# Kernel tuning notes

Measured on AMD Instinct MI355X. Metric: run time of the kernel, lower is better.

Reference implementation:

```python
import math
import jax, jax.numpy as jnp
from jax import lax
import numpy as np


D_MODEL = 1024
BATCH = 4
SEQ = 8192
DEPTH = 4

MIX_WIDTH = 2 * D_MODEL
CONV_WIDTH = MIX_WIDTH // 2
CONV_K = 3
ATTN_HEAD_DIM = 64
ATTN_HEADS = (MIX_WIDTH - CONV_WIDTH) // ATTN_HEAD_DIM
ATTN_WIDTH = ATTN_HEADS * ATTN_HEAD_DIM
DILATED_PATTERNS = ((128, 1), (512, 4), (2048, 16))
ATTN_BLOCK = 128
REL_BUCKETS = 32
REL_MAX_DISTANCE = 2048
HGRN_HEADS = 16
HGRN_KEY_DIM = 128
HGRN_VAL_DIM = MIX_WIDTH // HGRN_HEADS
HGRN_CHUNK = 64
EPS = 1e-6
N_EVEN = (DEPTH + 1) // 2
N_ODD = DEPTH // 2
EVEN_SPLITS = (CONV_WIDTH, CONV_WIDTH, CONV_WIDTH, ATTN_WIDTH, ATTN_WIDTH, ATTN_WIDTH, MIX_WIDTH)
ODD_SPLITS = (HGRN_HEADS * HGRN_KEY_DIM, HGRN_HEADS * HGRN_KEY_DIM, HGRN_HEADS * HGRN_VAL_DIM, MIX_WIDTH)
EVEN_IN = sum(EVEN_SPLITS)
ODD_IN = sum(ODD_SPLITS)


def split_cols(t, sizes):
    idx = np.cumsum(sizes)[:-1].tolist()
    return jnp.split(t, idx, axis=-1)


def rms_norm(x, gain):
    xf = x.astype(jnp.float32)
    return xf * lax.rsqrt(jnp.mean(xf * xf, axis=-1, keepdims=True) + EPS) * gain.astype(jnp.float32)


def t5_bucket(distance):
    max_exact = REL_BUCKETS // 2
    scaled = jnp.log(jnp.maximum(distance, max_exact).astype(jnp.float32) / max_exact) / math.log(REL_MAX_DISTANCE / max_exact)
    large = jnp.minimum(max_exact + (scaled * (REL_BUCKETS - max_exact)).astype(jnp.int32), REL_BUCKETS - 1)
    return jnp.where(distance < max_exact, distance, large)


def dilated_window_attention(q, k, v, rel_bias, window, dilation):
    b, h, s, dh = q.shape
    blk = ATTN_BLOCK
    n_back = window // dilation
    assert n_back <= blk
    l_pad = -(-s // (dilation * blk)) * blk
    s_pad = l_pad * dilation
    nb = l_pad // blk

    def to_blocks(t):
        t = jnp.pad(t, ((0, 0), (0, 0), (0, s_pad - s), (0, 0)))
        t = t.reshape(b, h, l_pad, dilation, dh).transpose(0, 1, 3, 2, 4)
        return t.reshape(b, h, dilation, nb, blk, dh)

    def with_prev(t):
        prev = jnp.pad(t[:, :, :, :-1], ((0, 0), (0, 0), (0, 0), (1, 0), (0, 0), (0, 0)))
        return jnp.concatenate([prev, t], axis=4)

    qb = to_blocks(q)
    kk = with_prev(to_blocks(k))
    vv = with_prev(to_blocks(v))
    qi = jnp.arange(blk)[:, None]
    kj = jnp.arange(2 * blk)[None, :]
    delta = blk + qi - kj
    band = (delta >= 0) & (delta <= n_back)
    bucket = t5_bucket(jnp.maximum(delta, 0) * dilation)
    bias = rel_bias.astype(jnp.float32)[bucket].transpose(2, 0, 1)
    not_before_start = (jnp.arange(nb)[:, None, None] > 0) | (kj[None] >= blk)
    mask = band[None] & not_before_start
    logits = jnp.einsum('bhrnqd,bhrnkd->bhrnqk', qb, kk) + bias[None, :, None, None]
    logits = jnp.where(mask, logits, -jnp.inf)
    m = jnp.max(logits, axis=-1, keepdims=True)
    p = jnp.exp(logits - m)
    den = jnp.sum(p, axis=-1, keepdims=True)
    o = jnp.einsum('bhrnqk,bhrnkd->bhrnqd', p, vv) / den
    lse = (m + jnp.log(den))[..., 0]

    def from_blocks(t, tail):
        t = t.reshape((b, h, dilation, l_pad) + tail)
        t = jnp.moveaxis(t, 2, 3).reshape((b, h, s_pad) + tail)
        return t[:, :, :s]

    return from_blocks(o, (dh,)), from_blocks(lse, ())


def conv_attention_mixer(h, w_in, conv_w, q_gain, k_gain, rel_bias, w_out):
    b, s, _ = h.shape
    gate_b, gate_c, xa, q, k, v, z = split_cols(h @ w_in.astype(h.dtype), EVEN_SPLITS)
    u = gate_c * xa
    conv = lax.conv_general_dilated(u, conv_w[:, None, :].astype(u.dtype), window_strides=(1,),
                                    padding=((CONV_K - 1, 0),), dimension_numbers=('NWC', 'WIO', 'NWC'),
                                    feature_group_count=CONV_WIDTH)
    y_conv = gate_b * conv
    def heads(t, gain):
        return rms_norm(t.reshape(b, s, ATTN_HEADS, ATTN_HEAD_DIM), gain).transpose(0, 2, 1, 3)
    qh = heads(q, q_gain) * (ATTN_HEAD_DIM ** -0.5)
    kh = heads(k, k_gain)
    vh = v.astype(jnp.float32).reshape(b, s, ATTN_HEADS, ATTN_HEAD_DIM).transpose(0, 2, 1, 3)
    outs, lses = [], []
    for window, dilation in DILATED_PATTERNS:
        o_p, lse_p = dilated_window_attention(qh, kh, vh, rel_bias, window, dilation)
        outs.append(o_p)
        lses.append(lse_p)
    weights = jax.nn.softmax(jnp.stack(lses), axis=0)
    o = jnp.sum(weights[..., None] * jnp.stack(outs), axis=0)
    y_attn = o.transpose(0, 2, 1, 3).reshape(b, s, ATTN_WIDTH)
    y = jnp.concatenate([y_conv, y_attn.astype(y_conv.dtype)], axis=-1) * jax.nn.silu(z)
    return y @ w_out.astype(y.dtype)


def hgrn2_chunk_scan(q, k, v, log_f):
    b, h, s, dk = q.shape
    dv = v.shape[-1]
    c = HGRN_CHUNK
    nc = s // c

    def chunks(t):
        return t.reshape(b, h, nc, c, t.shape[-1]).transpose(2, 0, 1, 3, 4)

    causal = jnp.tril(jnp.ones((c, c), dtype=bool))

    def step(state, inp):
        qc, kc, vc, gc = inp
        gcum = jnp.cumsum(gc, axis=2)
        o_inter = jnp.einsum('bhtk,bhkv->bhtv', qc * jnp.exp(gcum), state)
        diff = gcum[:, :, :, None, :] - gcum[:, :, None, :, :]
        decay = jnp.exp(jnp.where(causal[:, :, None], diff, -jnp.inf))
        scores = jnp.einsum('bhtk,bhsk,bhtsk->bhts', qc, kc, decay)
        o_intra = jnp.einsum('bhts,bhsv->bhtv', scores, vc)
        g_last = gcum[:, :, -1:, :]
        new_state = state * jnp.exp(g_last[:, :, 0, :, None]) + jnp.einsum('bhsk,bhsv->bhkv', kc * jnp.exp(g_last - gcum), vc)
        return new_state, o_inter + o_intra

    state0 = jnp.zeros((b, h, dk, dv), jnp.float32)
    _, o = lax.scan(step, state0, (chunks(q), chunks(k), chunks(v), chunks(log_f)))
    return o.transpose(1, 2, 0, 3, 4).reshape(b, h, s, dv)


def hgrn2_mixer(h, w_in, lower_bound, o_gain, w_out):
    b, s, _ = h.shape
    q, f_pre, i, z = split_cols(h @ w_in.astype(h.dtype), ODD_SPLITS)
    f_pre = f_pre.astype(jnp.float32)
    lb = lower_bound
    log_f = jnp.logaddexp(jnp.log(lb), jnp.log1p(-lb) + jax.nn.log_sigmoid(f_pre))
    k = (1.0 - lb) * jax.nn.sigmoid(-f_pre)

    def heads(t, dim):
        return t.astype(jnp.float32).reshape(b, s, HGRN_HEADS, dim).transpose(0, 2, 1, 3)

    o = hgrn2_chunk_scan(heads(jax.nn.silu(q), HGRN_KEY_DIM), heads(k, HGRN_KEY_DIM),
                         heads(i, HGRN_VAL_DIM), heads(log_f, HGRN_KEY_DIM))
    o = rms_norm(o.transpose(0, 2, 1, 3), o_gain.reshape(HGRN_HEADS, HGRN_VAL_DIM)).reshape(b, s, MIX_WIDTH)
    y = o * jax.nn.silu(z)
    return y @ w_out.astype(y.dtype)


def setup_inputs(seed: int = 0) -> dict:
    key = jax.random.key(seed)
    ks = jax.random.split(key, 13)
    f32 = jnp.float32
    nrm = jax.random.normal
    return {
        'x': nrm(ks[0], (BATCH, SEQ, D_MODEL), f32),
        'ln_even': 1.0 + 0.1 * nrm(ks[1], (N_EVEN, D_MODEL), f32),
        'w_in_even': nrm(ks[2], (N_EVEN, D_MODEL, EVEN_IN), f32) * D_MODEL ** -0.5,
        'conv_w': nrm(ks[3], (N_EVEN, CONV_K, CONV_WIDTH), f32) * CONV_K ** -0.5,
        'q_gain': 1.0 + 0.1 * nrm(ks[4], (N_EVEN, ATTN_HEAD_DIM), f32),
        'k_gain': 1.0 + 0.1 * nrm(ks[5], (N_EVEN, ATTN_HEAD_DIM), f32),
        'w_out_even': nrm(ks[6], (N_EVEN, MIX_WIDTH, D_MODEL), f32) * MIX_WIDTH ** -0.5,
        'rel_bias': 0.5 * nrm(ks[7], (REL_BUCKETS, ATTN_HEADS), f32),
        'ln_odd': 1.0 + 0.1 * nrm(ks[8], (N_ODD, D_MODEL), f32),
        'w_in_odd': nrm(ks[9], (N_ODD, D_MODEL, ODD_IN), f32) * D_MODEL ** -0.5,
        'lower_bounds': 0.5 * nrm(ks[10], (N_ODD, HGRN_HEADS * HGRN_KEY_DIM), f32),
        'o_gain': 1.0 + 0.1 * nrm(ks[11], (N_ODD, MIX_WIDTH), f32),
        'w_out_odd': nrm(ks[12], (N_ODD, MIX_WIDTH, D_MODEL), f32) * MIX_WIDTH ** -0.5,
    }


def reference(x, ln_even, w_in_even, conv_w, q_gain, k_gain, w_out_even, rel_bias,
              ln_odd, w_in_odd, lower_bounds, o_gain, w_out_odd):
    lbs = jnp.cumsum(jax.nn.softmax(lower_bounds.astype(jnp.float32), axis=0), axis=0)
    lbs = lbs - lbs[0:1]
    for layer in range(DEPTH):
        j = layer // 2
        if layer % 2 == 0:
            hn = rms_norm(x, ln_even[j])
            delta = conv_attention_mixer(hn, w_in_even[j], conv_w[j], q_gain[j], k_gain[j], rel_bias, w_out_even[j])
        else:
            hn = rms_norm(x, ln_odd[j])
            delta = hgrn2_mixer(hn, w_in_odd[j], lbs[j], o_gain[j], w_out_odd[j])
        x = x + delta.astype(x.dtype)
    return x
```

## Files before the change

kernel.hip:

```cpp
#include <hip/hip_runtime.h>
#include <hip/hip_cooperative_groups.h>
#include <cstdio>
#include <cstdint>
namespace cg = cooperative_groups;
namespace pg8 {
#define PG8_LAS __attribute__((address_space(3)))
typedef unsigned short bf16_t;
typedef short bf16x8 __attribute__((ext_vector_type(8)));
typedef float f32x4 __attribute__((ext_vector_type(4)));
typedef unsigned u32x4 __attribute__((ext_vector_type(4)));
constexpr int BM = 256, BK = 64, HALF = 128, HTB = HALF * BK * 2  , STAGE_BYTES = 8 * HTB, NXCD = 8, WGM = 8;

__host__ __device__ __forceinline__ int lds_byte(int r, int c) { const int st = (r >> 4) * 2 + (c >> 5), rr = r & 15, cc = c & 31, ob = rr * 64 + cc * 2; return st * 1024 + (ob ^ (((ob >> 9) & 1) << 5)); }
__host__ __device__ __forceinline__ void stage_rc(int b, int& R, int& C) { const int st = b / 1024, sb = b % 1024, swz = sb ^ (((sb >> 9) & 1) << 5); R = (st >> 1) * 16 + swz / 64; C = (st & 1) * 32 + (swz % 64) / 2; }
__host__ __device__ __forceinline__ int perm32(int rho) { const int n = rho >> 4, i = rho & 15; return 8 * (i >> 2) + 4 * n + (i & 3); }

struct Unit { int pm, pn; };
struct Gemm { const bf16_t* A; const bf16_t* Bt; int M, N, K; };

struct StaticOrder {
    int nM, nN, nwg, G, c;
    __host__ __device__ void init(int M, int N, int G_, int c_) { nM = M / BM; nN = N / BM; nwg = nM * nN; G = G_; c = c_; }
    __host__ __device__ bool next(int i, Unit& u) const {
        const long L = (long)i * G + c; if (L >= nwg) return false;
        int wgid = (int)L; { const int q = nwg / NXCD, r = nwg % NXCD, xcd = wgid % NXCD, off = wgid / NXCD; wgid = (xcd < r ? xcd * (q + 1) : r * (q + 1) + (xcd - r) * q) + off; }
        const int nig = WGM * nN, gid = wgid / nig, fm = gid * WGM, gsz = (nM - fm) < WGM ? (nM - fm) : WGM;
        u.pm = fm + ((wgid % nig) % gsz); u.pn = (wgid % nig) / gsz; return true;
    }
    __device__ __forceinline__ void a_ready(const Unit&) const {}
    __device__ __forceinline__ void done(const Unit&) const {}
};

__device__ __forceinline__ unsigned cvt_pk_bf16(float lo, float hi) { unsigned r; asm volatile("v_cvt_pk_bf16_f32 %0, %1, %2" : "=v"(r) : "v"(lo), "v"(hi)); return r; }
template <class Epi, class Sched, bool ALIGN_EPI = false, bool SP2 = false>
__device__ __forceinline__ void gemm_phase(PG8_LAS unsigned char* lds, const Gemm g, const Sched& S, const Epi& E) {
    int tid_raw = threadIdx.x; asm volatile("" : "+v"(tid_raw)); const int tid = tid_raw, wid = __builtin_amdgcn_readfirstlane(tid >> 6), lane = tid & 63, wr = wid >> 2, wc = wid & 3, fr = lane & 15, fq = lane >> 4;
    const int K = g.K, nt = K / BK;
    unsigned voffA[2], voffB[2];
#pragma unroll
    for (int i = 0; i < 2; ++i) { int R, C; stage_rc(tid * 16 + i * 8192, R, C); const int Rb = Epi::PERM ? ((R & ~31) + perm32(R & 31)) : R;
        voffA[i] = (unsigned)(R * K + C) * 2u; voffB[i] = (unsigned)(Rb * K + C) * 2u; }
    const size_t kstep = (size_t)(BK * 2);
    const size_t hstep = (size_t)HALF * K * 2;
    const size_t tstep = 2 * hstep;
    const unsigned ldsw = (unsigned)wid * 1024u;
    const int aoff = lds_byte(wr * 64 + fr, fq * 8), boff = lds_byte(wc * 32 + fr, fq * 8);
#define PG8_SA(b, h) (((b) * 2 + (h)) * HTB)
#define PG8_SB(b, h) ((4 + (b) * 2 + (h)) * HTB)
#define PG8_STAGE(bufoff, gbase, voff) do { _Pragma("unroll") for (int _i = 0; _i < 2; ++_i) \
        __builtin_amdgcn_global_load_lds((const unsigned*)((const char*)(gbase) + (voff)[_i]), (PG8_LAS unsigned*)(lds + (bufoff) + ldsw + _i * 8192), 16, 0, 0); } while (0)
#define PG8_LDA(dst, b, h) do { _Pragma("unroll") for (int m = 0; m < 4; ++m) _Pragma("unroll") for (int k = 0; k < 2; ++k) dst[m][k] = *(const PG8_LAS bf16x8*)(lds + PG8_SA(b, h) + aoff + m * 2048 + k * 1024); } while (0)
#define PG8_LDB(dst, b, h) do { _Pragma("unroll") for (int n = 0; n < 2; ++n) _Pragma("unroll") for (int k = 0; k < 2; ++k) dst[n][k] = *(const PG8_LAS bf16x8*)(lds + PG8_SB(b, h) + boff + n * 2048 + k * 1024); } while (0)
#define PG8_MMA(ai, bj, At, Bt) do { __builtin_amdgcn_s_setprio(1); _Pragma("unroll") for (int m = 0; m < 4; ++m) _Pragma("unroll") for (int n = 0; n < 2; ++n) _Pragma("unroll") for (int k = 0; k < 2; ++k) \
        acc[ai][bj][m][n] = __builtin_amdgcn_mfma_f32_16x16x32_bf16(Bt[n][k], At[m][k], acc[ai][bj][m][n], 0, 0, 0); __builtin_amdgcn_s_setprio(0); } while (0)
#define PG8_WAIT_V(n) asm volatile("s_waitcnt vmcnt(" #n ")" ::: "memory")
#define PG8_WAIT_L(n) asm volatile("s_waitcnt lgkmcnt(" #n ")" ::: "memory")
#define PG8_BAR __builtin_amdgcn_s_barrier()
#define PG8_SCHED __builtin_amdgcn_sched_barrier(0)
    Unit cur, nxt; int ui = 0;
    if (!S.next(0, cur)) return;
    f32x4 acc[2][2][4][2];
#pragma unroll
    for (int a = 0; a < 2; ++a)
#pragma unroll
        for (int b = 0; b < 2; ++b)
#pragma unroll
            for (int m = 0; m < 4; ++m)
#pragma unroll
                for (int n = 0; n < 2; ++n) acc[a][b][m][n] = (f32x4){0.f, 0.f, 0.f, 0.f};
    bf16x8 At[4][2], B0[2][2], B1[2][2];
    const char* cA = (const char*)g.A + (size_t)cur.pm * tstep; const char* cB = (const char*)g.Bt + (size_t)cur.pn * tstep;
    S.a_ready(cur);
    if constexpr (SP2) {
        PG8_STAGE(PG8_SB(0, 0), cB, voffB); PG8_STAGE(PG8_SB(0, 1), cB + hstep, voffB); PG8_STAGE(PG8_SA(0, 0), cA, voffA); PG8_STAGE(PG8_SA(0, 1), cA + hstep, voffA);
        if (wr == 1) PG8_BAR;
        PG8_WAIT_V(2); PG8_BAR;
        PG8_STAGE(PG8_SB(1, 0), cB + kstep, voffB); PG8_STAGE(PG8_SA(1, 0), cA + kstep, voffA); PG8_STAGE(PG8_SB(1, 1), cB + hstep + kstep, voffB);
        PG8_WAIT_V(6); PG8_BAR;
    } else {
        PG8_STAGE(PG8_SB(0, 0), cB, voffB); PG8_STAGE(PG8_SA(0, 0), cA, voffA); PG8_STAGE(PG8_SB(0, 1), cB + hstep, voffB); PG8_STAGE(PG8_SA(0, 1), cA + hstep, voffA);
        if (wr == 1) PG8_BAR;
        PG8_WAIT_V(4); PG8_BAR;
        PG8_STAGE(PG8_SB(1, 0), cB + kstep, voffB); PG8_STAGE(PG8_SA(1, 0), cA + kstep, voffA); PG8_STAGE(PG8_SB(1, 1), cB + hstep + kstep, voffB);
        PG8_WAIT_V(6); PG8_BAR;
    }
    for (;;) {
        const bool has_next = S.next(ui + 1, nxt);
        const char* nA = has_next ? (const char*)g.A + (size_t)nxt.pm * tstep : cA; const char* nB = has_next ? (const char*)g.Bt + (size_t)nxt.pn * tstep : cB;
        for (int t = 0; t < nt; t += 2) {
            const bool last = (t == nt - 2);
            const char* a1 = cA + (size_t)(t + 1) * kstep;
            const char* a2 = last ? nA : cA + (size_t)(t + 2) * kstep; const char* b2 = last ? nB : cB + (size_t)(t + 2) * kstep;
            const char* a3 = a2 + kstep; const char* b3 = b2 + kstep;
            if (last && has_next) S.a_ready(nxt);
            if constexpr (SP2) {
            PG8_LDB(B0, 0, 0); PG8_LDB(B1, 0, 1); PG8_SCHED; PG8_LDA(At, 0, 0); PG8_STAGE(PG8_SA(1, 1), a1 + hstep, voffA);
            PG8_WAIT_V(8); PG8_WAIT_L(0); PG8_BAR; PG8_MMA(0, 0, At, B0); PG8_MMA(0, 1, At, B1); PG8_BAR; PG8_SCHED;
            PG8_LDA(At, 0, 1); PG8_STAGE(PG8_SB(0, 0), b2, voffB); PG8_STAGE(PG8_SB(0, 1), b2 + hstep, voffB); PG8_STAGE(PG8_SA(0, 0), a2, voffA);
            PG8_WAIT_V(8); PG8_WAIT_L(0); PG8_BAR; PG8_MMA(1, 0, At, B0); PG8_MMA(1, 1, At, B1); PG8_BAR; PG8_SCHED;
            PG8_LDB(B0, 1, 0); PG8_LDB(B1, 1, 1); PG8_SCHED; PG8_LDA(At, 1, 0); PG8_STAGE(PG8_SA(0, 1), a2 + hstep, voffA);
            PG8_WAIT_V(8); PG8_WAIT_L(0); PG8_BAR; PG8_MMA(0, 0, At, B0); PG8_MMA(0, 1, At, B1); PG8_BAR; PG8_SCHED;
            PG8_LDA(At, 1, 1); PG8_STAGE(PG8_SB(1, 0), b3, voffB); PG8_STAGE(PG8_SB(1, 1), b3 + hstep, voffB); PG8_STAGE(PG8_SA(1, 0), a3, voffA);
            PG8_WAIT_V(8); PG8_WAIT_L(0); PG8_BAR; PG8_MMA(1, 0, At, B0); PG8_MMA(1, 1, At, B1); PG8_BAR; PG8_SCHED;
            } else {
            PG8_LDB(B0, 0, 0); PG8_SCHED; PG8_LDA(At, 0, 0); PG8_STAGE(PG8_SA(1, 1), a1 + hstep, voffA);
            PG8_WAIT_L(8); PG8_BAR; PG8_WAIT_L(0); PG8_MMA(0, 0, At, B0); PG8_BAR; PG8_SCHED;
            PG8_LDB(B1, 0, 1); PG8_STAGE(PG8_SB(0, 0), b2, voffB);
            PG8_BAR; PG8_WAIT_L(0); PG8_MMA(0, 1, At, B1); PG8_BAR;
            PG8_LDA(At, 0, 1); PG8_STAGE(PG8_SA(0, 0), a2, voffA);
            PG8_BAR; PG8_WAIT_L(0); PG8_MMA(1, 0, At, B0); PG8_BAR; PG8_SCHED;
            PG8_STAGE(PG8_SB(0, 1), b2 + hstep, voffB);
            PG8_WAIT_V(6); PG8_BAR; PG8_MMA(1, 1, At, B1); PG8_BAR;
            PG8_LDB(B0, 1, 0); PG8_SCHED; PG8_LDA(At, 1, 0); PG8_STAGE(PG8_SA(0, 1), a2 + hstep, voffA);
            PG8_WAIT_L(8); PG8_BAR; PG8_WAIT_L(0); PG8_MMA(0, 0, At, B0); PG8_BAR; PG8_SCHED;
            PG8_LDB(B1, 1, 1); PG8_STAGE(PG8_SB(1, 0), b3, voffB);
            PG8_BAR; PG8_WAIT_L(0); PG8_MMA(0, 1, At, B1); PG8_BAR;
            PG8_LDA(At, 1, 1); PG8_STAGE(PG8_SA(1, 0), a3, voffA);
            PG8_BAR; PG8_WAIT_L(0); PG8_MMA(1, 0, At, B0); PG8_BAR; PG8_SCHED;
            PG8_STAGE(PG8_SB(1, 1), b3 + hstep, voffB);
            PG8_WAIT_V(6); PG8_BAR; PG8_MMA(1, 1, At, B1); PG8_BAR;
            }
        }
        if constexpr (ALIGN_EPI) { if (wr == 0) PG8_BAR; }
        if constexpr (!Epi::AFTER_DRAIN) { E(acc, cur, wr, wc, fr, fq); S.done(cur); }
        if (!has_next) break;
#pragma unroll
        for (int a = 0; a < 2; ++a)
#pragma unroll
            for (int b = 0; b < 2; ++b)
#pragma unroll
                for (int m = 0; m < 4; ++m)
#pragma unroll
                    for (int n = 0; n < 2; ++n) acc[a][b][m][n] = (f32x4){0.f, 0.f, 0.f, 0.f};
        cur = nxt; cA = nA; cB = nB; ++ui;
        if constexpr (ALIGN_EPI) { if (wr == 1) PG8_BAR; }
    }
    PG8_WAIT_V(0);
    if constexpr (!ALIGN_EPI) { if (wr == 0) PG8_BAR; }
    PG8_BAR;
    if constexpr (Epi::AFTER_DRAIN) { E.fused(acc, cur, wr, wc, fr, fq, lds, wid, lane); S.done(cur); }
#undef PG8_SA
#undef PG8_SB
#undef PG8_STAGE
#undef PG8_LDA
#undef PG8_LDB
#undef PG8_MMA
#undef PG8_WAIT_V
#undef PG8_WAIT_L
#undef PG8_BAR
#undef PG8_SCHED
}
}

constexpr int D = 1024, SEQ = 8192, NBATCH = 4, NTOK = NBATCH * SEQ, PW = 8192, MW = 2048;
constexpr float EPS = 1e-6f;
constexpr size_t MiB = 1u << 20;
constexpr size_t WS_WIN = 0, WS_WOUT = 16 * MiB, WS_MISC = 20 * MiB, WS_BAR = 23 * MiB, WS_PROJ = 24 * MiB;
constexpr int LDS_BYTES = 147456;
typedef unsigned short bf16;
typedef unsigned v4u __attribute__((ext_vector_type(4)));
typedef float f32x4 __attribute__((ext_vector_type(4)));
#define LAS __attribute__((address_space(3)))

__device__ __forceinline__ float bf2f(unsigned short b) { return __uint_as_float(((unsigned)b) << 16); }
__device__ __forceinline__ unsigned f2bf(float f) { unsigned u = __float_as_uint(f); return (u + 0x7fffu + ((u >> 16) & 1u)) >> 16; }
__device__ __forceinline__ unsigned pk2(float lo, float hi) { return f2bf(lo) | (f2bf(hi) << 16); }
__device__ __forceinline__ float wave_sum(float v) {
#pragma unroll
    for (int o = 1; o < 64; o <<= 1) v += __shfl_xor(v, o);
    return v;
}
__device__ __forceinline__ float wave_max(float v) {
#pragma unroll
    for (int o = 1; o < 64; o <<= 1) v = fmaxf(v, __shfl_xor(v, o));
    return v;
}
__device__ __forceinline__ float silu_f(float x) { return x * __builtin_amdgcn_rcpf(1.f + __builtin_amdgcn_exp2f(x * -1.4426950408889634f)); }
__device__ __forceinline__ void unpack8(const v4u w, float (&f)[8]) {
    f[0] = __uint_as_float(w.x << 16); f[1] = __uint_as_float(w.x & 0xffff0000u);
    f[2] = __uint_as_float(w.y << 16); f[3] = __uint_as_float(w.y & 0xffff0000u);
    f[4] = __uint_as_float(w.z << 16); f[5] = __uint_as_float(w.z & 0xffff0000u);
    f[6] = __uint_as_float(w.w << 16); f[7] = __uint_as_float(w.w & 0xffff0000u);
}

struct EpiProj {
    static constexpr bool PERM = true, AFTER_DRAIN = false;
    pg8::bf16_t* O; int odd; const float* lb;
    __device__ __forceinline__ void operator()(const pg8::f32x4 (&acc)[2][2][4][2], const pg8::Unit& u, int wr, int wc, int fr, int fq) const {
        const int row0 = u.pm * 256 + wr * 64 + fr, col0 = u.pn * 256 + wc * 32 + 8 * fq;
        int act;
        if (!odd) act = (u.pn >= 24) ? 1 : 0; else act = (u.pn < 8) ? 1 : (u.pn < 16 ? 2 : (u.pn < 24 ? 0 : 1));
        pg8::f32x4 lbv[2][2];
#pragma unroll
        for (int bj = 0; bj < 2; ++bj)
#pragma unroll
            for (int n = 0; n < 2; ++n) lbv[bj][n] = (act == 2) ? *(const pg8::f32x4*)(lb + (col0 - 2048) + bj * 128 + 4 * n) : (pg8::f32x4){0.f, 0.f, 0.f, 0.f};
#pragma unroll
        for (int ai = 0; ai < 2; ++ai)
#pragma unroll
            for (int m = 0; m < 4; ++m) { pg8::bf16_t* rowp = O + (size_t)(row0 + ai * 128 + m * 16) * PW + col0;
#pragma unroll
                for (int bj = 0; bj < 2; ++bj) { pg8::f32x4 v0 = acc[ai][bj][m][0], v1 = acc[ai][bj][m][1];
                    if (act == 1) {
#pragma unroll
                        for (int e = 0; e < 4; ++e) { v0[e] = silu_f(v0[e]); v1[e] = silu_f(v1[e]); } }
                    else if (act == 2) {
#pragma unroll
                        for (int e = 0; e < 4; ++e) { const float s0 = __builtin_amdgcn_rcpf(1.f + __builtin_amdgcn_exp2f(v0[e] * -1.4426950408889634f)), s1 = __builtin_amdgcn_rcpf(1.f + __builtin_amdgcn_exp2f(v1[e] * -1.4426950408889634f));
                            v0[e] = __builtin_amdgcn_logf(lbv[bj][0][e] + (1.f - lbv[bj][0][e]) * s0) * 0.6931471805599453f; v1[e] = __builtin_amdgcn_logf(lbv[bj][1][e] + (1.f - lbv[bj][1][e]) * s1) * 0.6931471805599453f; } }
                    pg8::u32x4 w; w.x = pg8::cvt_pk_bf16(v0[0], v0[1]); w.y = pg8::cvt_pk_bf16(v0[2], v0[3]); w.z = pg8::cvt_pk_bf16(v1[0], v1[1]); w.w = pg8::cvt_pk_bf16(v1[2], v1[3]);
                    *(pg8::u32x4*)(rowp + bj * 128) = w; } }
    }
};
struct EpiRes {
    static constexpr bool PERM = false, AFTER_DRAIN = false;
    const float* base; float* out;
    __device__ __forceinline__ void operator()(const pg8::f32x4 (&acc)[2][2][4][2], const pg8::Unit& u, int wr, int wc, int fr, int fq) const {
        const int row0 = u.pm * 256 + wr * 64 + fr, col0 = u.pn * 256 + wc * 32 + 4 * fq;
#pragma unroll
        for (int ai = 0; ai < 2; ++ai)
#pragma unroll
            for (int m = 0; m < 4; ++m) { const size_t off = (size_t)(row0 + ai * 128 + m * 16) * D + col0;
#pragma unroll
                for (int bj = 0; bj < 2; ++bj)
#pragma unroll
                    for (int n = 0; n < 2; ++n) { const pg8::f32x4 b = *(const pg8::f32x4*)(base + off + bj * 128 + n * 16);
                        *(pg8::f32x4*)(out + off + bj * 128 + n * 16) = b + acc[ai][bj][m][n]; } }
    }
};

__device__ __forceinline__ void transpose_item(const float* W, int K, int N, const float* gain, bf16* WT, LAS float* scr, int item, int lane) {
    const int nblk = N / 32, kb = item / nblk, nb = item % nblk, k0 = 64 * kb, n0 = 32 * nb;
#pragma unroll 8
    for (int i = 0; i < 32; ++i) { const int kk = 2 * i + (lane >> 5); float w = W[(size_t)(k0 + kk) * N + n0 + (lane & 31)]; if (gain) w *= gain[k0 + kk]; scr[kk * 33 + (lane & 31)] = w; }
    asm volatile("s_waitcnt lgkmcnt(0)" ::: "memory");
    const int c = lane & 7;
#pragma unroll
    for (int j = 0; j < 4; ++j) { const int n = (lane >> 3) + 8 * j; const LAS float* s = scr + (8 * c) * 33 + n;
        v4u o; o.x = pk2(s[0 * 33], s[1 * 33]); o.y = pk2(s[2 * 33], s[3 * 33]); o.z = pk2(s[4 * 33], s[5 * 33]); o.w = pk2(s[6 * 33], s[7 * 33]);
        *(v4u*)(WT + (size_t)(n0 + n) * K + k0 + 8 * c) = o; }
    asm volatile("s_waitcnt lgkmcnt(0)" ::: "memory");
}
__device__ __forceinline__ void norm_rows(const float* x, bf16* xn, int nrows, int gw, int ngw, int lane) {
    for (int m = gw; m < nrows; m += ngw) {
        const f32x4* xr = (const f32x4*)(x + (size_t)m * D) + lane;
        f32x4 v[4]; float s = 0.f;
#pragma unroll
        for (int j = 0; j < 4; ++j) { v[j] = xr[64 * j]; s += (v[j].x * v[j].x + v[j].y * v[j].y) + (v[j].z * v[j].z + v[j].w * v[j].w); }
        const float rstd = rsqrtf(wave_sum(s) * (1.f / D) + EPS);
        unsigned long long* o8 = (unsigned long long*)(xn + (size_t)m * D) + lane;
#pragma unroll
        for (int j = 0; j < 4; ++j) o8[64 * j] = (unsigned long long)pk2(v[j].x * rstd, v[j].y * rstd) | ((unsigned long long)pk2(v[j].z * rstd, v[j].w * rstd) << 32);
    }
}

__device__ __forceinline__ void attn_scalar(const bf16* proj, bf16* y, int TOKG, const float* qgain, const float* kgain, const float* rel_bias,
                                            unsigned char* lds, int tid, int lane, int wave, int gw, int ngw) {
    int* btab = (int*)lds;
    float* wq = (float*)(lds + 2048 + wave * 2304);
    float* wp = wq + 64;
    for (int e = tid; e < 448; e += 512) {
        int bk = -1;
        if (e < 387) { const int p = e / 129, jj = e - 129 * p, dist = jj << (2 * p);
            if (dist < 16) bk = dist; else { const float sc = logf((float)dist / 16.f) / logf(128.f); int lg = 16 + (int)(sc * 16.f); bk = lg < 31 ? lg : 31; } }
        btab[e] = bk;
    }
    __syncthreads();
    const float qgl = qgain[lane] * 0.125f, kgl = kgain[lane];
    const int nitems = TOKG * 16;
    for (int it = gw; it < nitems; it += ngw) {
        const int t = it & (SEQ - 1), bh = it >> 13, h = bh & 15, bl = bh >> 4;
        const size_t rowb = (size_t)bl * SEQ;
        const bf16* prow = proj + (rowb + t) * PW;
        const float q = bf2f(prow[3072 + h * 64 + lane]);
        const float ss = wave_sum(q * q);
        wq[lane] = q * rsqrtf(ss * (1.f / 64.f) + EPS) * qgl * kgl;
        asm volatile("s_waitcnt lgkmcnt(0)" ::: "memory");
        float lg[7]; float mx = -INFINITY;
#pragma unroll
        for (int r = 0; r < 7; ++r) {
            const int e = lane + 64 * r; const int bk = btab[e];
            const int p = e / 129, jj = e - 129 * p; const int tk = t - (jj << (2 * p));
            float l = -INFINITY;
            if (bk >= 0 && tk >= 0) {
                const v4u* kr = (const v4u*)(proj + (rowb + tk) * PW + 4096 + h * 64);
                float dot = 0.f, ks = 0.f;
#pragma unroll
                for (int c8 = 0; c8 < 8; ++c8) { float f[8]; unpack8(kr[c8], f);
#pragma unroll
                    for (int i = 0; i < 8; ++i) { dot += wq[c8 * 8 + i] * f[i]; ks += f[i] * f[i]; } }
                l = dot * rsqrtf(ks * (1.f / 64.f) + EPS) + rel_bias[bk * 16 + h];
            }
            lg[r] = l; mx = fmaxf(mx, l);
        }
        mx = wave_max(mx);
        float sum = 0.f;
#pragma unroll
        for (int r = 0; r < 7; ++r) { const float pe = (lg[r] == -INFINITY) ? 0.f : __expf(lg[r] - mx); wp[lane + 64 * r] = pe; sum += pe; }
        sum = wave_sum(sum);
        asm volatile("s_waitcnt lgkmcnt(0)" ::: "memory");
        float o = 0.f;
        const bf16* vbase = proj + rowb * PW + 5120 + h * 64 + lane;
#pragma unroll
        for (int p = 0; p < 3; ++p) {
#pragma unroll 8
            for (int jj = 0; jj <= 128; ++jj) { int tk = t - (jj << (2 * p)); const float pe = wp[p * 129 + jj]; if (tk < 0) tk = t;
                o += pe * bf2f(vbase[(size_t)tk * PW]); }
        }
        const float z = bf2f(prow[6144 + 1024 + h * 64 + lane]);
        y[(rowb + t) * MW + 1024 + h * 64 + lane] = (bf16)f2bf(o / sum * z);
    }
}
__device__ __forceinline__ void conv_scalar(const bf16* proj, bf16* y, int TOKG, const float* convw, int lane, int gw, int ngw) {
    for (int it = gw; it < TOKG; it += ngw) {
        const int t = it & (SEQ - 1); const bf16* prow = proj + (size_t)it * PW;
#pragma unroll
        for (int i = 0; i < 2; ++i) { const int c0 = lane * 8 + 512 * i;
            float acc[8] = {0.f, 0.f, 0.f, 0.f, 0.f, 0.f, 0.f, 0.f};
#pragma unroll
            for (int dt = 0; dt < 3; ++dt) { const int tt = t - 2 + dt;
                if (tt >= 0) { const bf16* pr = prow - (size_t)(2 - dt) * PW; float gc[8], xa[8];
                    unpack8(*(const v4u*)(pr + 1024 + c0), gc); unpack8(*(const v4u*)(pr + 2048 + c0), xa);
#pragma unroll
                    for (int e = 0; e < 8; ++e) acc[e] += convw[dt * 1024 + c0 + e] * (gc[e] * xa[e]); } }
            float gb[8], z[8]; unpack8(*(const v4u*)(prow + c0), gb); unpack8(*(const v4u*)(prow + 6144 + c0), z);
            v4u o; o.x = pk2(gb[0] * acc[0] * z[0], gb[1] * acc[1] * z[1]); o.y = pk2(gb[2] * acc[2] * z[2], gb[3] * acc[3] * z[3]);
            o.z = pk2(gb[4] * acc[4] * z[4], gb[5] * acc[5] * z[5]); o.w = pk2(gb[6] * acc[6] * z[6], gb[7] * acc[7] * z[7]);
            *(v4u*)(y + (size_t)it * MW + c0) = o; }
    }
}


typedef short bf16x8 __attribute__((ext_vector_type(8)));
typedef float f32x16 __attribute__((ext_vector_type(16)));
typedef __bf16 bf16x2_t __attribute__((ext_vector_type(2)));
typedef float f32x2_t __attribute__((ext_vector_type(2)));
typedef unsigned v2u __attribute__((ext_vector_type(2)));
__device__ __forceinline__ unsigned pkbf(float lo, float hi) { const f32x2_t v = {lo, hi}; const bf16x2_t b = __builtin_convertvector(v, bf16x2_t); return __builtin_bit_cast(unsigned, b); }
constexpr int ATT_KS = 0, ATT_KSTR = 144, ATT_VT = 384 * 144, ATT_VSTR = 776, ATT_BIAS = ATT_VT + 64 * 776;
__device__ __forceinline__ void attn_mfma(const bf16* proj, bf16* part, float* lse, int TOKG, const float* qgain, const float* kgain, const float* rel_bias,
                                          unsigned char* lds, int tid, int lane, int wave, int bid, int G) {
    LAS unsigned char* L = (LAS unsigned char*)lds;
    const int nunits = (TOKG / SEQ) * 16 * 96;
    const int c = lane & 31, hh = lane >> 5, c8 = tid & 7;
    float kg[8];
#pragma unroll
    for (int e = 0; e < 8; ++e) kg[e] = kgain[c8 * 8 + e];
    for (int u = bid; u < nunits; u += G) {
        const int i = u & 31, pbh = u >> 5, p = pbh % 3, bh = pbh / 3, h = bh & 15, bl = bh >> 4;
        const int dsh = 2 * p, d = 1 << dsh, r = i & (d - 1), qb = i >> dsh, m0 = qb * 256;
        const size_t rowb = (size_t)bl * SEQ;
        __syncthreads();
        if (tid < 192) { float tv = -INFINITY; const int dl = 160 - tid;
            if (dl >= 0 && dl <= 128) { const int dist = dl << dsh; int bk;
                if (dist < 16) bk = dist; else { const float scl = logf((float)dist / 16.f) / logf(128.f); const int lg = 16 + (int)(scl * 16.f); bk = lg < 31 ? lg : 31; }
                tv = rel_bias[bk * 16 + h] * 1.4426950408889634f; }
            ((LAS float*)(L + ATT_BIAS))[tid] = tv; }
#pragma unroll 1
        for (int it = 0; it < 6; ++it) {
            const int kk = (tid + 512 * it) >> 3, m = m0 - 128 + kk;
            v4u kw = {0u, 0u, 0u, 0u}, vw = {0u, 0u, 0u, 0u};
            if (m >= 0) { const bf16* rp = proj + (rowb + ((size_t)m << dsh) + r) * PW + h * 64 + c8 * 8; kw = *(const v4u*)(rp + 4096); vw = *(const v4u*)(rp + 5120); }
            float f[8]; unpack8(kw, f); float ss = 0.f;
#pragma unroll
            for (int e = 0; e < 8; ++e) ss += f[e] * f[e];
            ss += __shfl_xor(ss, 1); ss += __shfl_xor(ss, 2); ss += __shfl_xor(ss, 4);
            const float rs = rsqrtf(ss * (1.f / 64.f) + EPS);
            v4u ko; ko.x = pkbf(f[0] * rs * kg[0], f[1] * rs * kg[1]); ko.y = pkbf(f[2] * rs * kg[2], f[3] * rs * kg[3]); ko.z = pkbf(f[4] * rs * kg[4], f[5] * rs * kg[5]); ko.w = pkbf(f[6] * rs * kg[6], f[7] * rs * kg[7]);
            *(LAS v4u*)(L + ATT_KS + kk * ATT_KSTR + c8 * 16) = ko;
            LAS unsigned short* vt = (LAS unsigned short*)(L + ATT_VT + (c8 * 8) * ATT_VSTR + kk * 2);
            vt[0 * (ATT_VSTR / 2)] = (unsigned short)(vw.x & 0xffffu); vt[1 * (ATT_VSTR / 2)] = (unsigned short)(vw.x >> 16);
            vt[2 * (ATT_VSTR / 2)] = (unsigned short)(vw.y & 0xffffu); vt[3 * (ATT_VSTR / 2)] = (unsigned short)(vw.y >> 16);
            vt[4 * (ATT_VSTR / 2)] = (unsigned short)(vw.z & 0xffffu); vt[5 * (ATT_VSTR / 2)] = (unsigned short)(vw.z >> 16);
            vt[6 * (ATT_VSTR / 2)] = (unsigned short)(vw.w & 0xffffu); vt[7 * (ATT_VSTR / 2)] = (unsigned short)(vw.w >> 16);
        }
        const size_t orow = rowb + ((size_t)(m0 + 32 * wave + c) << dsh) + r;
        bf16x8 qf[4];
        { const bf16* qp = proj + orow * PW + 3072 + h * 64 + 8 * hh; float qv[4][8]; float ss = 0.f;
#pragma unroll
            for (int s = 0; s < 4; ++s) { unpack8(*(const v4u*)(qp + 16 * s), qv[s]);
#pragma unroll
                for (int e = 0; e < 8; ++e) ss += qv[s][e] * qv[s][e]; }
            ss += __shfl_xor(ss, 32);
            const float rs = rsqrtf(ss * (1.f / 64.f) + EPS) * (0.125f * 1.4426950408889634f);
#pragma unroll
            for (int s = 0; s < 4; ++s) { const f32x4 g0 = *(const f32x4*)(qgain + 16 * s + 8 * hh), g1 = *(const f32x4*)(qgain + 16 * s + 8 * hh + 4);
                v4u w; w.x = pkbf(qv[s][0] * rs * g0.x, qv[s][1] * rs * g0.y); w.y = pkbf(qv[s][2] * rs * g0.z, qv[s][3] * rs * g0.w);
                w.z = pkbf(qv[s][4] * rs * g1.x, qv[s][5] * rs * g1.y); w.w = pkbf(qv[s][6] * rs * g1.z, qv[s][7] * rs * g1.w); qf[s] = __builtin_bit_cast(bf16x8, w); } }
        __syncthreads();
        f32x16 sc[5];
#pragma unroll
        for (int j = 0; j < 5; ++j) {
#pragma unroll
            for (int e = 0; e < 16; ++e) sc[j][e] = 0.f;
#pragma unroll
            for (int s = 0; s < 4; ++s) { const bf16x8 kf = *(const LAS bf16x8*)(L + ATT_KS + (32 * wave + 32 * j + c) * ATT_KSTR + (16 * s + 8 * hh) * 2);
                sc[j] = __builtin_amdgcn_mfma_f32_32x32x16_bf16(kf, qf[s], sc[j], 0, 0, 0); } }
        const LAS float* tb = (const LAS float*)(L + ATT_BIAS) + (32 + 4 * hh - c);
        float mx = -INFINITY;
#pragma unroll
        for (int j = 0; j < 5; ++j)
#pragma unroll
            for (int e = 0; e < 16; ++e) sc[j][e] += tb[32 * j + (e & 3) + 8 * (e >> 2)];
        if (m0 == 0 && wave < 4) {
#pragma unroll
            for (int j = 0; j < 5; ++j)
#pragma unroll
                for (int e = 0; e < 16; ++e) if (32 * wave + 4 * hh + 32 * j + (e & 3) + 8 * (e >> 2) < 128) sc[j][e] = -INFINITY; }
#pragma unroll
        for (int j = 0; j < 5; ++j)
#pragma unroll
            for (int e = 0; e < 16; ++e) mx = fmaxf(mx, sc[j][e]);
        mx = fmaxf(mx, __shfl_xor(mx, 32));
        float l = 0.f;
#pragma unroll
        for (int j = 0; j < 5; ++j)
#pragma unroll
            for (int e = 0; e < 16; ++e) { const float pe = __builtin_amdgcn_exp2f(sc[j][e] - mx); sc[j][e] = pe; l += pe; }
        l += __shfl_xor(l, 32);
        f32x16 o[2];
#pragma unroll
        for (int e = 0; e < 16; ++e) { o[0][e] = 0.f; o[1][e] = 0.f; }
#pragma unroll
        for (int j = 0; j < 5; ++j)
#pragma unroll
            for (int s2 = 0; s2 < 2; ++s2) {
                v4u pw; pw.x = pkbf(sc[j][8 * s2 + 0], sc[j][8 * s2 + 1]); pw.y = pkbf(sc[j][8 * s2 + 2], sc[j][8 * s2 + 3]); pw.z = pkbf(sc[j][8 * s2 + 4], sc[j][8 * s2 + 5]); pw.w = pkbf(sc[j][8 * s2 + 6], sc[j][8 * s2 + 7]);
                const bf16x8 pf = __builtin_bit_cast(bf16x8, pw);
                const int kb = 32 * wave + 32 * j + 16 * s2 + 4 * hh;
#pragma unroll
                for (int dt = 0; dt < 2; ++dt) { const LAS unsigned char* vp = L + ATT_VT + (32 * dt + c) * ATT_VSTR + kb * 2;
                    const v2u lo = *(const LAS v2u*)vp, hi = *(const LAS v2u*)(vp + 16);
                    v4u vw4; vw4.x = lo.x; vw4.y = lo.y; vw4.z = hi.x; vw4.w = hi.y;
                    o[dt] = __builtin_amdgcn_mfma_f32_32x32x16_bf16(__builtin_bit_cast(bf16x8, vw4), pf, o[dt], 0, 0, 0); } }
        const float inv = 1.f / l;
        bf16* op = part + ((size_t)p * TOKG + orow) * 1024 + h * 64 + 4 * hh;
#pragma unroll
        for (int dt = 0; dt < 2; ++dt)
#pragma unroll
            for (int g4 = 0; g4 < 4; ++g4) { v2u w; w.x = pkbf(o[dt][4 * g4] * inv, o[dt][4 * g4 + 1] * inv); w.y = pkbf(o[dt][4 * g4 + 2] * inv, o[dt][4 * g4 + 3] * inv);
                *(v2u*)(op + 32 * dt + 8 * g4) = w; }
        if (hh == 0) lse[((size_t)p * TOKG + orow) * 16 + h] = mx * 0.6931471805599453f + __logf(l);
    }
}
__device__ __forceinline__ void merge_conv(const bf16* proj, const bf16* part, const float* lse, bf16* y, int TOKG, const float* convw, int lane, int gw, int ngw) {
    for (int it = gw; it < TOKG; it += ngw) {
        const int t = it & (SEQ - 1); const bf16* prow = proj + (size_t)it * PW;
#pragma unroll
        for (int i = 0; i < 2; ++i) { const int c0 = lane * 8 + 512 * i;
            float acc[8] = {0.f, 0.f, 0.f, 0.f, 0.f, 0.f, 0.f, 0.f};
#pragma unroll
            for (int dt = 0; dt < 3; ++dt) { const int tt = t - 2 + dt;
                if (tt >= 0) { const bf16* pr = prow - (size_t)(2 - dt) * PW; float gc[8], xa[8];
                    unpack8(*(const v4u*)(pr + 1024 + c0), gc); unpack8(*(const v4u*)(pr + 2048 + c0), xa);
#pragma unroll
                    for (int e = 0; e < 8; ++e) acc[e] += convw[dt * 1024 + c0 + e] * (gc[e] * xa[e]); } }
            float gb[8], z[8]; unpack8(*(const v4u*)(prow + c0), gb); unpack8(*(const v4u*)(prow + 6144 + c0), z);
            v4u o; o.x = pk2(gb[0] * acc[0] * z[0], gb[1] * acc[1] * z[1]); o.y = pk2(gb[2] * acc[2] * z[2], gb[3] * acc[3] * z[3]);
            o.z = pk2(gb[4] * acc[4] * z[4], gb[5] * acc[5] * z[5]); o.w = pk2(gb[6] * acc[6] * z[6], gb[7] * acc[7] * z[7]);
            *(v4u*)(y + (size_t)it * MW + c0) = o; }
#pragma unroll
        for (int i = 0; i < 2; ++i) { const int c0 = lane * 8 + 512 * i, h = c0 >> 6;
            const float l0 = lse[((size_t)0 * TOKG + it) * 16 + h], l1 = lse[((size_t)1 * TOKG + it) * 16 + h], l2 = lse[((size_t)2 * TOKG + it) * 16 + h];
            const float mx = fmaxf(l0, fmaxf(l1, l2)); float w0 = __expf(l0 - mx), w1 = __expf(l1 - mx), w2 = __expf(l2 - mx); const float inv = 1.f / (w0 + w1 + w2); w0 *= inv; w1 *= inv; w2 *= inv;
            float a0[8], a1[8], a2[8], z[8];
            unpack8(*(const v4u*)(part + ((size_t)0 * TOKG + it) * 1024 + c0), a0); unpack8(*(const v4u*)(part + ((size_t)1 * TOKG + it) * 1024 + c0), a1); unpack8(*(const v4u*)(part + ((size_t)2 * TOKG + it) * 1024 + c0), a2);
            unpack8(*(const v4u*)(prow + 6144 + 1024 + c0), z);
            float r[8];
#pragma unroll
            for (int e = 0; e < 8; ++e) r[e] = (w0 * a0[e] + w1 * a1[e] + w2 * a2[e]) * z[e];
            v4u o; o.x = pk2(r[0], r[1]); o.y = pk2(r[2], r[3]); o.z = pk2(r[4], r[5]); o.w = pk2(r[6], r[7]);
            *(v4u*)(y + (size_t)it * MW + 1024 + c0) = o; }
    }
}

__device__ __forceinline__ void hgrn_scalar(const bf16* proj, bf16* y, int TOKG, const float* ogain, unsigned char* lds, int tid, int lane, int wave, int bid, int G) {
    float* sq = (float*)lds; float* sf = sq + 4096; float* sk = sf + 4096; float* sv = sk + 4096; float* sop = sv + 4096;
    const int nseq = (TOKG / SEQ) * 16;
    const int v = tid & 127, kq = tid >> 7;
    for (int s = bid; s < nseq; s += G) {
        const int bl = s >> 4, h = s & 15; const size_t rowb = (size_t)bl * SEQ;
        float S[32];
#pragma unroll
        for (int i = 0; i < 32; ++i) S[i] = 0.f;
        const float og0 = ogain[h * 128 + lane], og1 = ogain[h * 128 + 64 + lane];
        for (int t0 = 0; t0 < SEQ; t0 += 32) {
#pragma unroll
            for (int i = 0; i < 8; ++i) { const int idx = tid + 512 * i, tt = idx >> 7, col = idx & 127; const bf16* prow = proj + (rowb + t0 + tt) * PW + h * 128 + col;
                sq[idx] = bf2f(prow[0]); const float f = __expf(bf2f(prow[2048])); sf[idx] = f; sk[idx] = 1.f - f; sv[idx] = bf2f(prow[4096]); }
            __syncthreads();
            for (int tt = 0; tt < 32; ++tt) {
                const float vv = sv[tt * 128 + v]; float acc = 0.f;
                const f32x4* pf = (const f32x4*)(sf + tt * 128 + kq * 32); const f32x4* pk = (const f32x4*)(sk + tt * 128 + kq * 32); const f32x4* pq = (const f32x4*)(sq + tt * 128 + kq * 32);
#pragma unroll
                for (int i4 = 0; i4 < 8; ++i4) { const f32x4 f = pf[i4], k = pk[i4], q = pq[i4];
#pragma unroll
                    for (int e = 0; e < 4; ++e) { S[i4 * 4 + e] = f[e] * S[i4 * 4 + e] + k[e] * vv; acc += q[e] * S[i4 * 4 + e]; } }
                sop[(kq * 32 + tt) * 128 + v] = acc;
            }
            __syncthreads();
#pragma unroll
            for (int i2 = 0; i2 < 4; ++i2) { const int tt = wave + 8 * i2;
                float o0 = 0.f, o1 = 0.f;
#pragma unroll
                for (int k4 = 0; k4 < 4; ++k4) { o0 += sop[(k4 * 32 + tt) * 128 + lane]; o1 += sop[(k4 * 32 + tt) * 128 + 64 + lane]; }
                const float rstd = rsqrtf(wave_sum(o0 * o0 + o1 * o1) * (1.f / 128.f) + EPS);
                const bf16* prow = proj + (rowb + t0 + tt) * PW + 6144 + h * 128;
                bf16* yr = y + (rowb + t0 + tt) * MW + h * 128;
                yr[lane] = (bf16)f2bf(o0 * rstd * og0 * bf2f(prow[lane])); yr[64 + lane] = (bf16)f2bf(o1 * rstd * og1 * bf2f(prow[64 + lane])); }
            __syncthreads();
        }
    }
}


typedef float f32x4h __attribute__((ext_vector_type(4)));
typedef float f32x2h __attribute__((ext_vector_type(2)));
#define MFMA16(a, b, c) __builtin_amdgcn_mfma_f32_16x16x32_bf16((a), (b), (c), 0, 0, 0)
constexpr float LOG2E = 1.4426950408889634f;
constexpr int HS = 144, HQS = 272;
constexpr int H1_KT = 0, H1_VT = 128 * HS, H1_SEG = 2 * 128 * HS;
constexpr int H3_QH = 0, H3_QM = 64 * HQS, H3_KM = 2 * 64 * HQS, H3_VT = 3 * 64 * HQS, H3_AM = H3_VT + 128 * HS, H3_SEG = H3_AM + 64 * HS, H3_RED = H3_SEG + 4096;
__device__ __forceinline__ float lo16(unsigned w) { return __uint_as_float(w << 16); }
__device__ __forceinline__ float hi16(unsigned w) { return __uint_as_float(w & 0xffff0000u); }
__device__ __forceinline__ void hgrn_h1(const bf16* proj, bf16* ST, float* dec, int TOKG, unsigned char* lds, int tid, int lane, int wave, int bid, int G) {
    LAS unsigned char* L = (LAS unsigned char*)lds;
    LAS float* segtot = (LAS float*)(L + H1_SEG);
    const int nunits = (TOKG / SEQ) * 16 * 128;
    const int fr = lane & 15, fq = lane >> 4;
    unsigned rg[8], rv[8];
#define H1_LOAD(u_) do { const int cch_ = (u_) & 127, seq_ = (u_) >> 7; const unsigned* pb_ = (const unsigned*)(proj + ((size_t)(seq_ >> 4) * SEQ + cch_ * 64 + wave * 8) * PW + (seq_ & 15) * 128) + lane; \
        _Pragma("unroll") for (int i = 0; i < 8; ++i) { rg[i] = pb_[(size_t)i * (PW / 2) + 1024]; rv[i] = pb_[(size_t)i * (PW / 2) + 2048]; } } while (0)
    if (bid < nunits) H1_LOAD(bid);
    for (int u = bid; u < nunits; u += G) {
        float gc0[8], gc1[8], kv0[8], kv1[8]; float run0 = 0.f, run1 = 0.f; v4u vv0, vv1;
#pragma unroll
        for (int i = 0; i < 8; ++i) { const float g0 = lo16(rg[i]) * LOG2E, g1 = hi16(rg[i]) * LOG2E; run0 += g0; run1 += g1; gc0[i] = run0; gc1[i] = run1;
            kv0[i] = 1.f - __builtin_amdgcn_exp2f(g0); kv1[i] = 1.f - __builtin_amdgcn_exp2f(g1); }
        vv0.x = (rv[0] & 0xffffu) | (rv[1] << 16); vv0.y = (rv[2] & 0xffffu) | (rv[3] << 16); vv0.z = (rv[4] & 0xffffu) | (rv[5] << 16); vv0.w = (rv[6] & 0xffffu) | (rv[7] << 16);
        vv1.x = (rv[0] >> 16) | (rv[1] & 0xffff0000u); vv1.y = (rv[2] >> 16) | (rv[3] & 0xffff0000u); vv1.z = (rv[4] >> 16) | (rv[5] & 0xffff0000u); vv1.w = (rv[6] >> 16) | (rv[7] & 0xffff0000u);
        if (u + G < nunits) H1_LOAD(u + G);
        __syncthreads();
        *(LAS f32x2h*)(segtot + wave * 128 + 2 * lane) = (f32x2h){run0, run1};
        *(LAS v4u*)(L + H1_VT + (2 * lane) * HS + wave * 16) = vv0; *(LAS v4u*)(L + H1_VT + (2 * lane + 1) * HS + wave * 16) = vv1;
        __syncthreads();
        float pre0 = 0.f, pre1 = 0.f, tot0 = 0.f, tot1 = 0.f;
#pragma unroll
        for (int s8 = 0; s8 < 8; ++s8) { const f32x2h t = *(const LAS f32x2h*)(segtot + s8 * 128 + 2 * lane); tot0 += t.x; tot1 += t.y; pre0 += (s8 < wave) ? t.x : 0.f; pre1 += (s8 < wave) ? t.y : 0.f; }
        { v4u a, b; const float e0 = tot0 - pre0, e1 = tot1 - pre1;
          a.x = pkbf(kv0[0] * __builtin_amdgcn_exp2f(e0 - gc0[0]), kv0[1] * __builtin_amdgcn_exp2f(e0 - gc0[1])); a.y = pkbf(kv0[2] * __builtin_amdgcn_exp2f(e0 - gc0[2]), kv0[3] * __builtin_amdgcn_exp2f(e0 - gc0[3]));
          a.z = pkbf(kv0[4] * __builtin_amdgcn_exp2f(e0 - gc0[4]), kv0[5] * __builtin_amdgcn_exp2f(e0 - gc0[5])); a.w = pkbf(kv0[6] * __builtin_amdgcn_exp2f(e0 - gc0[6]), kv0[7] * __builtin_amdgcn_exp2f(e0 - gc0[7]));
          b.x = pkbf(kv1[0] * __builtin_amdgcn_exp2f(e1 - gc1[0]), kv1[1] * __builtin_amdgcn_exp2f(e1 - gc1[1])); b.y = pkbf(kv1[2] * __builtin_amdgcn_exp2f(e1 - gc1[2]), kv1[3] * __builtin_amdgcn_exp2f(e1 - gc1[3]));
          b.z = pkbf(kv1[4] * __builtin_amdgcn_exp2f(e1 - gc1[4]), kv1[5] * __builtin_amdgcn_exp2f(e1 - gc1[5])); b.w = pkbf(kv1[6] * __builtin_amdgcn_exp2f(e1 - gc1[6]), kv1[7] * __builtin_amdgcn_exp2f(e1 - gc1[7]));
          *(LAS v4u*)(L + H1_KT + (2 * lane) * HS + wave * 16) = a; *(LAS v4u*)(L + H1_KT + (2 * lane + 1) * HS + wave * 16) = b; }
        if (wave == 0) *(f32x2h*)(dec + (size_t)u * 128 + 2 * lane) = (f32x2h){__builtin_amdgcn_exp2f(tot0), __builtin_amdgcn_exp2f(tot1)};
        __syncthreads();
        f32x4h acc[8];
#pragma unroll
        for (int nk = 0; nk < 8; ++nk) acc[nk] = (f32x4h){0.f, 0.f, 0.f, 0.f};
        bf16x8 vf[2];
#pragma unroll
        for (int ks = 0; ks < 2; ++ks) vf[ks] = *(const LAS bf16x8*)(L + H1_VT + (16 * wave + fr) * HS + (32 * ks + 8 * fq) * 2);
#pragma unroll
        for (int nk = 0; nk < 8; ++nk)
#pragma unroll
            for (int ks = 0; ks < 2; ++ks) { const bf16x8 kf = *(const LAS bf16x8*)(L + H1_KT + (16 * nk + fr) * HS + (32 * ks + 8 * fq) * 2); acc[nk] = MFMA16(kf, vf[ks], acc[nk]); }
        bf16* sp = ST + (size_t)u * 16384 + (16 * wave + fr) * 128 + 4 * fq;
#pragma unroll
        for (int nk = 0; nk < 8; ++nk) { v2u w; w.x = pkbf(acc[nk][0], acc[nk][1]); w.y = pkbf(acc[nk][2], acc[nk][3]); *(v2u*)(sp + 16 * nk) = w; }
    }
#undef H1_LOAD
}
__device__ __forceinline__ void hgrn_h2(bf16* ST, const float* dec, int TOKG, int tid, int bid, int G) {
    const int nitems = (TOKG / SEQ) * 16 * 4096;
    for (int item = bid * 512 + tid; item < nitems; item += G * 512) {
        const int seq = item >> 12, rem = item & 4095;
        bf16* p = ST + (size_t)seq * (128 * 16384) + rem * 4;
        const float* dp = dec + (size_t)seq * (128 * 128) + (rem & 31) * 4;
        f32x4 S = {0.f, 0.f, 0.f, 0.f};
        for (int c0 = 0; c0 < 128; c0 += 8) {
            v2u uw[8]; f32x4 dv[8];
#pragma unroll
            for (int i = 0; i < 8; ++i) { uw[i] = *(const v2u*)(p + (size_t)(c0 + i) * 16384); dv[i] = *(const f32x4*)(dp + (c0 + i) * 128); }
#pragma unroll
            for (int i = 0; i < 8; ++i) { v2u o; o.x = pkbf(S.x, S.y); o.y = pkbf(S.z, S.w); *(v2u*)(p + (size_t)(c0 + i) * 16384) = o;
                S.x = S.x * dv[i].x + lo16(uw[i].x); S.y = S.y * dv[i].y + hi16(uw[i].x); S.z = S.z * dv[i].z + lo16(uw[i].y); S.w = S.w * dv[i].w + hi16(uw[i].y); }
        }
    }
}
__device__ __forceinline__ void hgrn_h3(const bf16* proj, const bf16* ST, bf16* y, int TOKG, const float* ogain, unsigned char* lds, int tid, int lane, int wave, int bid, int G) {
    LAS unsigned char* L = (LAS unsigned char*)lds;
    LAS float* segtot = (LAS float*)(L + H3_SEG); LAS float* red = (LAS float*)(L + H3_RED);
    const int nunits = (TOKG / SEQ) * 16 * 128;
    const int fr = lane & 15, fq = lane >> 4;
    unsigned rq[8], rg[8], rv[8];
#define H3_LOAD(u_) do { const int cch_ = (u_) & 127, seq_ = (u_) >> 7; const unsigned* pb_ = (const unsigned*)(proj + ((size_t)(seq_ >> 4) * SEQ + cch_ * 64 + wave * 8) * PW + (seq_ & 15) * 128) + lane; \
        _Pragma("unroll") for (int i = 0; i < 8; ++i) { rq[i] = pb_[(size_t)i * (PW / 2)]; rg[i] = pb_[(size_t)i * (PW / 2) + 1024]; rv[i] = pb_[(size_t)i * (PW / 2) + 2048]; } } while (0)
    if (bid < nunits) H3_LOAD(bid);
    for (int u = bid; u < nunits; u += G) {
        const int cch = u & 127, seq = u >> 7, h = seq & 15, bl = seq >> 4;
        const size_t rowc = (size_t)bl * SEQ + cch * 64;
        const int v0 = 16 * wave + 4 * fq;
        bf16x8 sf[4]; v2u zw[4];
        { const bf16* sp = ST + (size_t)u * 16384 + (16 * wave + fr) * 128 + 8 * fq;
#pragma unroll
          for (int ks = 0; ks < 4; ++ks) sf[ks] = *(const bf16x8*)(sp + 32 * ks);
#pragma unroll
          for (int t2 = 0; t2 < 4; ++t2) zw[t2] = *(const v2u*)(proj + (rowc + 16 * t2 + fr) * PW + 6144 + h * 128 + v0); }
        float gc0[8], gc1[8], kv0[8], kv1[8], qv0[8], qv1[8]; float run0 = 0.f, run1 = 0.f; v4u vv0, vv1;
#pragma unroll
        for (int i = 0; i < 8; ++i) { const float g0 = lo16(rg[i]) * LOG2E, g1 = hi16(rg[i]) * LOG2E; run0 += g0; run1 += g1; gc0[i] = run0; gc1[i] = run1;
            kv0[i] = 1.f - __builtin_amdgcn_exp2f(g0); kv1[i] = 1.f - __builtin_amdgcn_exp2f(g1); qv0[i] = lo16(rq[i]); qv1[i] = hi16(rq[i]); }
        vv0.x = (rv[0] & 0xffffu) | (rv[1] << 16); vv0.y = (rv[2] & 0xffffu) | (rv[3] << 16); vv0.z = (rv[4] & 0xffffu) | (rv[5] << 16); vv0.w = (rv[6] & 0xffffu) | (rv[7] << 16);
        vv1.x = (rv[0] >> 16) | (rv[1] & 0xffff0000u); vv1.y = (rv[2] >> 16) | (rv[3] & 0xffff0000u); vv1.z = (rv[4] >> 16) | (rv[5] & 0xffff0000u); vv1.w = (rv[6] >> 16) | (rv[7] & 0xffff0000u);
        if (u + G < nunits) H3_LOAD(u + G);
        __syncthreads();
        *(LAS f32x2h*)(segtot + wave * 128 + 2 * lane) = (f32x2h){run0, run1};
        *(LAS v4u*)(L + H3_VT + (2 * lane) * HS + wave * 16) = vv0; *(LAS v4u*)(L + H3_VT + (2 * lane + 1) * HS + wave * 16) = vv1;
        __syncthreads();
        { float pre0 = 0.f, pre1 = 0.f, gr0 = 0.f, gr1 = 0.f;
#pragma unroll
          for (int s8 = 0; s8 < 8; ++s8) { const f32x2h t = *(const LAS f32x2h*)(segtot + s8 * 128 + 2 * lane); pre0 += (s8 < wave) ? t.x : 0.f; pre1 += (s8 < wave) ? t.y : 0.f; if (s8 < 4) { gr0 += t.x; gr1 += t.y; } }
#pragma unroll
          for (int i = 0; i < 8; ++i) { const float c0 = pre0 + gc0[i], c1 = pre1 + gc1[i]; const int s = wave * 8 + i;
              *(LAS unsigned*)(L + H3_QH + s * HQS + lane * 4) = pkbf(qv0[i] * __builtin_amdgcn_exp2f(c0), qv1[i] * __builtin_amdgcn_exp2f(c1));
              *(LAS unsigned*)(L + H3_QM + s * HQS + lane * 4) = pkbf(qv0[i] * __builtin_amdgcn_exp2f(fminf(c0 - gr0, 115.f)), qv1[i] * __builtin_amdgcn_exp2f(fminf(c1 - gr1, 115.f)));
              *(LAS unsigned*)(L + H3_KM + s * HQS + lane * 4) = pkbf(kv0[i] * __builtin_amdgcn_exp2f(fminf(gr0 - c0, 115.f)), kv1[i] * __builtin_amdgcn_exp2f(fminf(gr1 - c1, 115.f))); } }
        __syncthreads();
        { const int tt = wave >> 1;
#pragma unroll
          for (int ss2 = 0; ss2 < 2; ++ss2) { const int ss = 2 * (wave & 1) + ss2; f32x4h a = {0.f, 0.f, 0.f, 0.f};
              if (ss <= tt) {
#pragma unroll
                  for (int ks = 0; ks < 4; ++ks) { const bf16x8 kmf = *(const LAS bf16x8*)(L + H3_KM + (16 * ss + fr) * HQS + (32 * ks + 8 * fq) * 2);
                      const bf16x8 qmf = *(const LAS bf16x8*)(L + H3_QM + (16 * tt + fr) * HQS + (32 * ks + 8 * fq) * 2); a = MFMA16(kmf, qmf, a); } }
              const int t = 16 * tt + fr, s0 = 16 * ss + 4 * fq;
              v2u w; w.x = pkbf(s0 <= t ? a[0] : 0.f, s0 + 1 <= t ? a[1] : 0.f); w.y = pkbf(s0 + 2 <= t ? a[2] : 0.f, s0 + 3 <= t ? a[3] : 0.f);
              *(LAS v2u*)(L + H3_AM + t * HS + s0 * 2) = w; } }
        __syncthreads();
        f32x4h acc[4];
#pragma unroll
        for (int t2 = 0; t2 < 4; ++t2) acc[t2] = (f32x4h){0.f, 0.f, 0.f, 0.f};
#pragma unroll
        for (int t2 = 0; t2 < 4; ++t2)
#pragma unroll
            for (int ks = 0; ks < 4; ++ks) { const bf16x8 qf = *(const LAS bf16x8*)(L + H3_QH + (16 * t2 + fr) * HQS + (32 * ks + 8 * fq) * 2); acc[t2] = MFMA16(sf[ks], qf, acc[t2]); }
        bf16x8 vf[2];
#pragma unroll
        for (int ks = 0; ks < 2; ++ks) vf[ks] = *(const LAS bf16x8*)(L + H3_VT + (16 * wave + fr) * HS + (32 * ks + 8 * fq) * 2);
#pragma unroll
        for (int t2 = 0; t2 < 4; ++t2)
#pragma unroll
            for (int ks = 0; ks < 2; ++ks) { const bf16x8 af = *(const LAS bf16x8*)(L + H3_AM + (16 * t2 + fr) * HS + (32 * ks + 8 * fq) * 2); acc[t2] = MFMA16(vf[ks], af, acc[t2]); }
#pragma unroll
        for (int t2 = 0; t2 < 4; ++t2) { float ss = acc[t2][0] * acc[t2][0] + acc[t2][1] * acc[t2][1] + acc[t2][2] * acc[t2][2] + acc[t2][3] * acc[t2][3];
            ss += __shfl_xor(ss, 16); ss += __shfl_xor(ss, 32); if (fq == 0) red[wave * 64 + 16 * t2 + fr] = ss; }
        __syncthreads();
        const f32x4 og = *(const f32x4*)(ogain + h * 128 + v0);
#pragma unroll
        for (int t2 = 0; t2 < 4; ++t2) { const int t = 16 * t2 + fr; float tot = 0.f;
#pragma unroll
            for (int w8 = 0; w8 < 8; ++w8) tot += red[w8 * 64 + t];
            const float rstd = rsqrtf(tot * (1.f / 128.f) + EPS);
            v2u w; w.x = pkbf(acc[t2][0] * rstd * og.x * lo16(zw[t2].x), acc[t2][1] * rstd * og.y * hi16(zw[t2].x));
            w.y = pkbf(acc[t2][2] * rstd * og.z * lo16(zw[t2].y), acc[t2][3] * rstd * og.w * hi16(zw[t2].y));
            *(v2u*)(y + (rowc + t) * MW + h * 128 + v0) = w; }
    }
#undef H3_LOAD
}

#define XB_TMO      128
#define XB_XCNT(j)  (256  + 64 * (j))
#define XB_XSUB(j)  (1280 + 64 * (j))
#define XB_XGEN(j)  (2304 + 64 * (j))
#define XB_TOP      3328
#define XB_TOPGEN   3392
#define XCD_BAR_WORDS 3456
#define XB_SPIN_CAP (1u << 18)

__device__ __forceinline__ unsigned xb_ld(unsigned* p)              { return __hip_atomic_load(p, __ATOMIC_RELAXED, __HIP_MEMORY_SCOPE_AGENT); }
__device__ __forceinline__ unsigned xb_add(unsigned* p, unsigned v) { return __hip_atomic_fetch_add(p, v, __ATOMIC_RELAXED, __HIP_MEMORY_SCOPE_AGENT); }
__device__ __forceinline__ unsigned xb_xcc_id() { return (unsigned)__builtin_amdgcn_s_getreg((3 << 11) | 20) & 0xFu; }
#define XB_SPIN(cond, bar) do { unsigned _sp = 0; while (cond) { __builtin_amdgcn_s_sleep(1); \
    if ((++_sp & 255u) == 0u) { if (xb_ld(&(bar)[XB_TMO])) break; if (_sp > XB_SPIN_CAP) { atomicAdd(&(bar)[XB_TMO], 1u); break; } } } } while (0)

struct XcdBarrier {
    unsigned* bar; unsigned x;
    volatile LAS unsigned* st;
};

__device__ __forceinline__ XcdBarrier xcd_barrier_post(unsigned* bar, volatile LAS unsigned* st) {
    XcdBarrier b; b.bar = bar; b.x = xb_xcc_id(); b.st = st;
    if (threadIdx.x == 0) (void)xb_add(&bar[XB_XCNT(b.x)], 1u);
    return b;
}
__device__ __forceinline__ void xcd_barrier_complete(unsigned* bar, unsigned x, unsigned& nloc, unsigned& nx) {
    const unsigned G = gridDim.x * gridDim.y * gridDim.z;
    unsigned sum, cnt, mine, sp = 0u;
    for (;;) {
        sum = 0u; cnt = 0u; mine = 0u;
#pragma unroll
        for (unsigned j = 0; j < 16; ++j) { const unsigned c = xb_ld(&bar[XB_XCNT(j)]); sum += c; cnt += (c > 0u) ? 1u : 0u; mine = (j == x) ? c : mine; }
        if (sum == G) break;
        __builtin_amdgcn_s_sleep(1);
        if ((++sp & 255u) == 0u) { if (xb_ld(&bar[XB_TMO])) break; if (sp > XB_SPIN_CAP) { atomicAdd(&bar[XB_TMO], 1u); break; } }
    }
    nloc = mine > 0u ? mine : 1u; nx = cnt > 0u ? cnt : 1u;
}

__device__ __forceinline__ void xcd_barrier(const XcdBarrier& b) {
    asm volatile("s_waitcnt vmcnt(0)" ::: "memory");
    __syncthreads();
    if (threadIdx.x == 0) {
        unsigned* bar = b.bar;
        __builtin_amdgcn_s_waitcnt(0);
        unsigned nloc = b.st[0], nx = b.st[1];
        if (nloc == 0u) { xcd_barrier_complete(bar, b.x, nloc, nx); b.st[0] = nloc; b.st[1] = nx; }
        const unsigned old = xb_add(&bar[XB_XSUB(b.x)], 1u);
        const unsigned gen = old / nloc;
        if (old + 1u == (gen + 1u) * nloc) {
            __builtin_amdgcn_fence(__ATOMIC_RELEASE, "agent");
            asm volatile("s_waitcnt vmcnt(0)" ::: "memory");
            const unsigned og = xb_add(&bar[XB_TOP], 1u);
            const unsigned tg = og / nx;
            if (og + 1u == (tg + 1u) * nx) xb_add(&bar[XB_TOPGEN], 1u);
            else XB_SPIN(xb_ld(&bar[XB_TOPGEN]) == tg, bar);
            __builtin_amdgcn_fence(__ATOMIC_ACQUIRE, "agent");
            xb_add(&bar[XB_XGEN(b.x)], 1u);
            asm volatile("s_waitcnt vmcnt(0)" ::: "memory");
        } else {
            XB_SPIN(xb_ld(&bar[XB_XGEN(b.x)]) == gen, bar);
            __builtin_amdgcn_fence(__ATOMIC_ACQUIRE, "agent");
            asm volatile("s_waitcnt vmcnt(0)" ::: "memory");
        }
    }
    __syncthreads();
}

__device__ __forceinline__ unsigned long long ldptr(LAS unsigned long long* tab, int i) { asm volatile("" ::: "memory"); const unsigned long long v = tab[i];
    const unsigned lo = __builtin_amdgcn_readfirstlane((unsigned)v), hi = __builtin_amdgcn_readfirstlane((unsigned)(v >> 32)); return ((unsigned long long)hi << 32) | lo; }
struct Args { const float* in[13]; float* out; unsigned char* ws; int ngroups; int pad; };
struct Ctx { int layer, g, NG, TOKG, j, even, tid, lane, wave, G, bid, gw, ngw; unsigned char* wsb; bf16 *Wt_in, *Wt_out, *proj, *ybuf, *xn; float* lbtab; size_t row0; };
__device__ __forceinline__ Ctx load_ctx(LAS unsigned long long* ptab) {
    Ctx c; const int step = (int)ldptr(ptab, 16); c.NG = (int)ldptr(ptab, 15); c.layer = step / c.NG; c.g = step - c.layer * c.NG; c.TOKG = NTOK / c.NG; c.j = c.layer >> 1; c.even = !(c.layer & 1);
    int tid_raw = threadIdx.x; asm volatile("" : "+v"(tid_raw)); c.tid = tid_raw; c.lane = c.tid & 63; c.wave = __builtin_amdgcn_readfirstlane(c.tid >> 6);
    c.G = gridDim.x; c.bid = blockIdx.x; c.gw = c.bid * 8 + c.wave; c.ngw = c.G * 8;
    c.wsb = (unsigned char*)ldptr(ptab, 14);
    c.Wt_in = (bf16*)(c.wsb + WS_WIN); c.Wt_out = (bf16*)(c.wsb + WS_WOUT); c.lbtab = (float*)(c.wsb + WS_MISC); c.proj = (bf16*)(c.wsb + WS_PROJ);
    c.ybuf = (bf16*)(c.wsb + WS_PROJ + (size_t)c.TOKG * (PW * 2)); c.xn = (bf16*)(c.wsb + WS_PROJ + (size_t)c.TOKG * (PW * 2 + MW * 2));
    c.row0 = (size_t)c.g * c.TOKG; return c;
}
#define ARGP(i) ((const float*)ldptr(ptab, (i)))
__global__ void __launch_bounds__(512, 2) fwd(Args a) {
    extern __shared__ __attribute__((aligned(16))) unsigned char lds[];
    cg::grid_group grid = cg::this_grid();
    LAS unsigned long long* ptab = (LAS unsigned long long*)((LAS unsigned char*)lds + 131072 + 1024);
    if (threadIdx.x == 0) {
#pragma unroll
        for (int i = 0; i < 13; ++i) ptab[i] = (unsigned long long)a.in[i];
        ptab[13] = (unsigned long long)a.out; ptab[14] = (unsigned long long)a.ws; ptab[15] = (unsigned long long)a.ngroups; ptab[16] = 0ull;
        ((LAS unsigned*)(ptab + 24))[0] = 0u; ((LAS unsigned*)(ptab + 24))[1] = 0u; }
    __syncthreads();
    (void)xcd_barrier_post((unsigned*)(ldptr(ptab, 14) + WS_BAR), (volatile LAS unsigned*)(ptab + 24));
#define GSYNC() do { XcdBarrier b_; b_.bar = (unsigned*)(ldptr(ptab, 14) + WS_BAR); b_.x = xb_xcc_id(); b_.st = (volatile LAS unsigned*)(ptab + 24); xcd_barrier(b_); } while (0)
    for (;;) {
        {
            const Ctx c = load_ctx(ptab);
            if (c.g == 0) {
                const float* w_in = (c.even ? ARGP(2) : ARGP(9)) + (size_t)c.j * D * PW;
                const float* ln = (c.even ? ARGP(1) : ARGP(8)) + (size_t)c.j * D;
                const float* w_out = (c.even ? ARGP(6) : ARGP(12)) + (size_t)c.j * MW * D;
                LAS float* scr = (LAS float*)((LAS unsigned char*)lds + c.wave * 16384);
                constexpr int I_IN = (D / 64) * (PW / 32), I_OUT = (MW / 64) * (D / 32);
                for (int it = c.gw; it < I_IN + I_OUT; it += c.ngw) {
                    if (it < I_IN) transpose_item(w_in, D, PW, ln, c.Wt_in, scr, it, c.lane);
                    else transpose_item(w_out, MW, D, nullptr, c.Wt_out, scr, it - I_IN, c.lane);
                }
                if (!c.even && c.bid == 0) { const float* lbp = ARGP(10);
                    for (int col = c.tid; col < 2048; col += 512) c.lbtab[col] = (c.j == 0) ? 0.f : 1.f / (1.f + expf(lbp[col] - lbp[2048 + col])); }
            }
            const float* xsrc = (c.layer == 0) ? ARGP(0) : ARGP(13);
            norm_rows(xsrc + c.row0 * D, c.xn, c.TOKG, c.gw, c.ngw, c.lane);
        }
        if ((int)ldptr(ptab, 16) == 0) grid.sync(); else GSYNC();
        {
            const Ctx c = load_ctx(ptab);
            pg8::Gemm gm{c.xn, c.Wt_in, c.TOKG, PW, D}; pg8::StaticOrder S; S.init(c.TOKG, PW, c.G, c.bid); EpiProj E{c.proj, c.even ? 0 : 1, c.lbtab};
            pg8::gemm_phase<EpiProj, pg8::StaticOrder, true, true>((PG8_LAS unsigned char*)lds, gm, S, E);
        }
        GSYNC();
        {
            const Ctx c = load_ctx(ptab);
            if (c.even) {
                attn_mfma(c.proj, c.xn, (float*)(c.xn + (size_t)c.TOKG * 3072), c.TOKG, ARGP(4) + c.j * 64, ARGP(5) + c.j * 64, ARGP(7), lds, c.tid, c.lane, c.wave, c.bid, c.G);
            } else {
                hgrn_h1(c.proj, c.xn, (float*)(c.wsb + WS_MISC + MiB), c.TOKG, lds, c.tid, c.lane, c.wave, c.bid, c.G);
            }
        }
        GSYNC();
        {
            const Ctx c = load_ctx(ptab);
            if (c.even) merge_conv(c.proj, c.xn, (const float*)(c.xn + (size_t)c.TOKG * 3072), c.ybuf, c.TOKG, ARGP(3) + c.j * 3 * 1024, c.lane, c.gw, c.ngw);
            else hgrn_h2(c.xn, (const float*)(c.wsb + WS_MISC + MiB), c.TOKG, c.tid, c.bid, c.G);
        }
        GSYNC();
        {
            const Ctx c = load_ctx(ptab);
            if (!c.even) hgrn_h3(c.proj, c.xn, c.ybuf, c.TOKG, ARGP(11) + c.j * MW, lds, c.tid, c.lane, c.wave, c.bid, c.G);
        }
        GSYNC();
        {
            const Ctx c = load_ctx(ptab);
            const float* xsrc = (c.layer == 0) ? ARGP(0) : ARGP(13);
            pg8::Gemm gm{c.ybuf, c.Wt_out, c.TOKG, D, MW}; pg8::StaticOrder S; S.init(c.TOKG, D, c.G, c.bid); EpiRes E{xsrc + c.row0 * D, (float*)ARGP(13) + c.row0 * D};
            pg8::gemm_phase<EpiRes, pg8::StaticOrder, true, true>((PG8_LAS unsigned char*)lds, gm, S, E);
        }
        GSYNC();
        const int step = (int)ldptr(ptab, 16), nsteps = 4 * (int)ldptr(ptab, 15);
        __syncthreads();
        if (threadIdx.x == 0) ptab[16] = (unsigned long long)(step + 1);
        __syncthreads();
        if (step + 1 >= nsteps) break;
    }
}

extern "C" void kernel_launch(void* const* d_in, const int* in_sizes, int n_in, void* d_out, int out_size, void* d_ws, size_t ws_size, hipStream_t stream) {
    static int grid = 0;
    if (grid == 0) {
        int dev = 0, cus = 0, per_cu = 0;
        if (hipGetDevice(&dev) != hipSuccess || hipDeviceGetAttribute(&cus, hipDeviceAttributeMultiprocessorCount, dev) != hipSuccess) { fprintf(stderr, "kernel_launch: device query failed\n"); grid = -1; return; }
        if (hipFuncSetAttribute((const void*)fwd, hipFuncAttributeMaxDynamicSharedMemorySize, LDS_BYTES) != hipSuccess) { fprintf(stderr, "kernel_launch: hipFuncSetAttribute failed\n"); grid = -1; return; }
        if (hipOccupancyMaxActiveBlocksPerMultiprocessor(&per_cu, (const void*)fwd, 512, LDS_BYTES) != hipSuccess || per_cu < 1) fprintf(stderr, "kernel_launch: occupancy query reports %d\n", per_cu);
        (void)hipGetLastError();
        grid = cus;
    }
    if (grid < 0) return;
    Args a{};
    for (int i = 0; i < 13; ++i) a.in[i] = (const float*)d_in[i];
    a.out = (float*)d_out; a.ws = (unsigned char*)d_ws;
    a.ngroups = (ws_size >= (size_t)472 * MiB) ? 2 : 4;
    if (hipMemsetAsync((char*)d_ws + WS_BAR, 0, 16384, stream) != hipSuccess) { fprintf(stderr, "kernel_launch: memset failed\n"); return; }
    void* args[] = {&a};
    hipError_t e = hipLaunchCooperativeKernel((const void*)fwd, dim3(grid), dim3(512), args, LDS_BYTES, stream);
    if (e != hipSuccess) fprintf(stderr, "kernel_launch: cooperative launch failed: %s (grid %d)\n", hipGetErrorString(e), grid);
}
```

Before: 5.417 ms.

## Restructure HGRN recurrence into two phases and tag global pointers

Replaces the three-phase HGRN path (h1/h2/h3) with a two-phase scheme (r1/r3), which removes one grid-wide synchronisation per odd layer and changes how the chunked recurrence state is computed and consumed. It also annotates global pointers with address_space(1) so the compiler can emit global rather than flat memory instructions, enlarges the LDS allocation, and moves the pointer table offset. The unused scalar attention and conv fallbacks are deleted. The new phase needs more LDS per block, which may affect occupancy.

```diff
diff --git a/kernel.hip b/kernel.hip
--- a/kernel.hip
+++ b/kernel.hip
@@ -156,11 +156,12 @@
 constexpr float EPS = 1e-6f;
 constexpr size_t MiB = 1u << 20;
 constexpr size_t WS_WIN = 0, WS_WOUT = 16 * MiB, WS_MISC = 20 * MiB, WS_BAR = 23 * MiB, WS_PROJ = 24 * MiB;
-constexpr int LDS_BYTES = 147456;
+constexpr int LDS_BYTES = 159744, PTAB_OFF = 155648;
 typedef unsigned short bf16;
 typedef unsigned v4u __attribute__((ext_vector_type(4)));
 typedef float f32x4 __attribute__((ext_vector_type(4)));
 #define LAS __attribute__((address_space(3)))
+#define GAS __attribute__((address_space(1)))
 
 __device__ __forceinline__ float bf2f(unsigned short b) { return __uint_as_float(((unsigned)b) << 16); }
 __device__ __forceinline__ unsigned f2bf(float f) { unsigned u = __float_as_uint(f); return (u + 0x7fffu + ((u >> 16) & 1u)) >> 16; }
@@ -185,7 +186,7 @@
 
 struct EpiProj {
     static constexpr bool PERM = true, AFTER_DRAIN = false;
-    pg8::bf16_t* O; int odd; const float* lb;
+    GAS pg8::bf16_t* O; int odd; const GAS float* lb;
     __device__ __forceinline__ void operator()(const pg8::f32x4 (&acc)[2][2][4][2], const pg8::Unit& u, int wr, int wc, int fr, int fq) const {
         const int row0 = u.pm * 256 + wr * 64 + fr, col0 = u.pn * 256 + wc * 32 + 8 * fq;
         int act;
@@ -194,11 +195,11 @@
 #pragma unroll
         for (int bj = 0; bj < 2; ++bj)
 #pragma unroll
-            for (int n = 0; n < 2; ++n) lbv[bj][n] = (act == 2) ? *(const pg8::f32x4*)(lb + (col0 - 2048) + bj * 128 + 4 * n) : (pg8::f32x4){0.f, 0.f, 0.f, 0.f};
+            for (int n = 0; n < 2; ++n) lbv[bj][n] = (act == 2) ? *(const GAS pg8::f32x4*)(lb + (col0 - 2048) + bj * 128 + 4 * n) : (pg8::f32x4){0.f, 0.f, 0.f, 0.f};
 #pragma unroll
         for (int ai = 0; ai < 2; ++ai)
 #pragma unroll
-            for (int m = 0; m < 4; ++m) { pg8::bf16_t* rowp = O + (size_t)(row0 + ai * 128 + m * 16) * PW + col0;
+            for (int m = 0; m < 4; ++m) { GAS pg8::bf16_t* rowp = O + (size_t)(row0 + ai * 128 + m * 16) * PW + col0;
 #pragma unroll
                 for (int bj = 0; bj < 2; ++bj) { pg8::f32x4 v0 = acc[ai][bj][m][0], v1 = acc[ai][bj][m][1];
                     if (act == 1) {
@@ -209,12 +210,12 @@
                         for (int e = 0; e < 4; ++e) { const float s0 = __builtin_amdgcn_rcpf(1.f + __builtin_amdgcn_exp2f(v0[e] * -1.4426950408889634f)), s1 = __builtin_amdgcn_rcpf(1.f + __builtin_amdgcn_exp2f(v1[e] * -1.4426950408889634f));
                             v0[e] = __builtin_amdgcn_logf(lbv[bj][0][e] + (1.f - lbv[bj][0][e]) * s0) * 0.6931471805599453f; v1[e] = __builtin_amdgcn_logf(lbv[bj][1][e] + (1.f - lbv[bj][1][e]) * s1) * 0.6931471805599453f; } }
                     pg8::u32x4 w; w.x = pg8::cvt_pk_bf16(v0[0], v0[1]); w.y = pg8::cvt_pk_bf16(v0[2], v0[3]); w.z = pg8::cvt_pk_bf16(v1[0], v1[1]); w.w = pg8::cvt_pk_bf16(v1[2], v1[3]);
-                    *(pg8::u32x4*)(rowp + bj * 128) = w; } }
+                    *(GAS pg8::u32x4*)(rowp + bj * 128) = w; } }
     }
 };
 struct EpiRes {
     static constexpr bool PERM = false, AFTER_DRAIN = false;
-    const float* base; float* out;
+    const GAS float* base; GAS float* out;
     __device__ __forceinline__ void operator()(const pg8::f32x4 (&acc)[2][2][4][2], const pg8::Unit& u, int wr, int wc, int fr, int fq) const {
         const int row0 = u.pm * 256 + wr * 64 + fr, col0 = u.pn * 256 + wc * 32 + 4 * fq;
 #pragma unroll
@@ -224,12 +225,12 @@
 #pragma unroll
                 for (int bj = 0; bj < 2; ++bj)
 #pragma unroll
-                    for (int n = 0; n < 2; ++n) { const pg8::f32x4 b = *(const pg8::f32x4*)(base + off + bj * 128 + n * 16);
-                        *(pg8::f32x4*)(out + off + bj * 128 + n * 16) = b + acc[ai][bj][m][n]; } }
+                    for (int n = 0; n < 2; ++n) { const pg8::f32x4 b = *(const GAS pg8::f32x4*)(base + off + bj * 128 + n * 16);
+                        *(GAS pg8::f32x4*)(out + off + bj * 128 + n * 16) = b + acc[ai][bj][m][n]; } }
     }
 };
 
-__device__ __forceinline__ void transpose_item(const float* W, int K, int N, const float* gain, bf16* WT, LAS float* scr, int item, int lane) {
+__device__ __forceinline__ void transpose_item(const GAS float* W, int K, int N, const GAS float* gain, GAS bf16* WT, LAS float* scr, int item, int lane) {
     const int nblk = N / 32, kb = item / nblk, nb = item % nblk, k0 = 64 * kb, n0 = 32 * nb;
 #pragma unroll 8
     for (int i = 0; i < 32; ++i) { const int kk = 2 * i + (lane >> 5); float w = W[(size_t)(k0 + kk) * N + n0 + (lane & 31)]; if (gain) w *= gain[k0 + kk]; scr[kk * 33 + (lane & 31)] = w; }
@@ -238,98 +239,21 @@
 #pragma unroll
     for (int j = 0; j < 4; ++j) { const int n = (lane >> 3) + 8 * j; const LAS float* s = scr + (8 * c) * 33 + n;
         v4u o; o.x = pk2(s[0 * 33], s[1 * 33]); o.y = pk2(s[2 * 33], s[3 * 33]); o.z = pk2(s[4 * 33], s[5 * 33]); o.w = pk2(s[6 * 33], s[7 * 33]);
-        *(v4u*)(WT + (size_t)(n0 + n) * K + k0 + 8 * c) = o; }
+        *(GAS v4u*)(WT + (size_t)(n0 + n) * K + k0 + 8 * c) = o; }
     asm volatile("s_waitcnt lgkmcnt(0)" ::: "memory");
 }
-__device__ __forceinline__ void norm_rows(const float* x, bf16* xn, int nrows, int gw, int ngw, int lane) {
+__device__ __forceinline__ void norm_rows(const GAS float* x, GAS bf16* xn, int nrows, int gw, int ngw, int lane) {
     for (int m = gw; m < nrows; m += ngw) {
-        const f32x4* xr = (const f32x4*)(x + (size_t)m * D) + lane;
+        const GAS f32x4* xr = (const GAS f32x4*)(x + (size_t)m * D) + lane;
         f32x4 v[4]; float s = 0.f;
 #pragma unroll
         for (int j = 0; j < 4; ++j) { v[j] = xr[64 * j]; s += (v[j].x * v[j].x + v[j].y * v[j].y) + (v[j].z * v[j].z + v[j].w * v[j].w); }
         const float rstd = rsqrtf(wave_sum(s) * (1.f / D) + EPS);
-        unsigned long long* o8 = (unsigned long long*)(xn + (size_t)m * D) + lane;
+        GAS unsigned long long* o8 = (GAS unsigned long long*)(xn + (size_t)m * D) + lane;
 #pragma unroll
         for (int j = 0; j < 4; ++j) o8[64 * j] = (unsigned long long)pk2(v[j].x * rstd, v[j].y * rstd) | ((unsigned long long)pk2(v[j].z * rstd, v[j].w * rstd) << 32);
     }
 }
-
-__device__ __forceinline__ void attn_scalar(const bf16* proj, bf16* y, int TOKG, const float* qgain, const float* kgain, const float* rel_bias,
-                                            unsigned char* lds, int tid, int lane, int wave, int gw, int ngw) {
-    int* btab = (int*)lds;
-    float* wq = (float*)(lds + 2048 + wave * 2304);
-    float* wp = wq + 64;
-    for (int e = tid; e < 448; e += 512) {
-        int bk = -1;
-        if (e < 387) { const int p = e / 129, jj = e - 129 * p, dist = jj << (2 * p);
-            if (dist < 16) bk = dist; else { const float sc = logf((float)dist / 16.f) / logf(128.f); int lg = 16 + (int)(sc * 16.f); bk = lg < 31 ? lg : 31; } }
-        btab[e] = bk;
-    }
-    __syncthreads();
-    const float qgl = qgain[lane] * 0.125f, kgl = kgain[lane];
-    const int nitems = TOKG * 16;
-    for (int it = gw; it < nitems; it += ngw) {
-        const int t = it & (SEQ - 1), bh = it >> 13, h = bh & 15, bl = bh >> 4;
-        const size_t rowb = (size_t)bl * SEQ;
-        const bf16* prow = proj + (rowb + t) * PW;
-        const float q = bf2f(prow[3072 + h * 64 + lane]);
-        const float ss = wave_sum(q * q);
-        wq[lane] = q * rsqrtf(ss * (1.f / 64.f) + EPS) * qgl * kgl;
-        asm volatile("s_waitcnt lgkmcnt(0)" ::: "memory");
-        float lg[7]; float mx = -INFINITY;
-#pragma unroll
-        for (int r = 0; r < 7; ++r) {
-            const int e = lane + 64 * r; const int bk = btab[e];
-            const int p = e / 129, jj = e - 129 * p; const int tk = t - (jj << (2 * p));
-            float l = -INFINITY;
-            if (bk >= 0 && tk >= 0) {
-                const v4u* kr = (const v4u*)(proj + (rowb + tk) * PW + 4096 + h * 64);
-                float dot = 0.f, ks = 0.f;
-#pragma unroll
-                for (int c8 = 0; c8 < 8; ++c8) { float f[8]; unpack8(kr[c8], f);
-#pragma unroll
-                    for (int i = 0; i < 8; ++i) { dot += wq[c8 * 8 + i] * f[i]; ks += f[i] * f[i]; } }
-                l = dot * rsqrtf(ks * (1.f / 64.f) + EPS) + rel_bias[bk * 16 + h];
-            }
-            lg[r] = l; mx = fmaxf(mx, l);
-        }
-        mx = wave_max(mx);
-        float sum = 0.f;
-#pragma unroll
-        for (int r = 0; r < 7; ++r) { const float pe = (lg[r] == -INFINITY) ? 0.f : __expf(lg[r] - mx); wp[lane + 64 * r] = pe; sum += pe; }
-        sum = wave_sum(sum);
-        asm volatile("s_waitcnt lgkmcnt(0)" ::: "memory");
-        float o = 0.f;
-        const bf16* vbase = proj + rowb * PW + 5120 + h * 64 + lane;
-#pragma unroll
-        for (int p = 0; p < 3; ++p) {
-#pragma unroll 8
-            for (int jj = 0; jj <= 128; ++jj) { int tk = t - (jj << (2 * p)); const float pe = wp[p * 129 + jj]; if (tk < 0) tk = t;
-                o += pe * bf2f(vbase[(size_t)tk * PW]); }
-        }
-        const float z = bf2f(prow[6144 + 1024 + h * 64 + lane]);
-        y[(rowb + t) * MW + 1024 + h * 64 + lane] = (bf16)f2bf(o / sum * z);
-    }
-}
-__device__ __forceinline__ void conv_scalar(const bf16* proj, bf16* y, int TOKG, const float* convw, int lane, int gw, int ngw) {
-    for (int it = gw; it < TOKG; it += ngw) {
-        const int t = it & (SEQ - 1); const bf16* prow = proj + (size_t)it * PW;
-#pragma unroll
-        for (int i = 0; i < 2; ++i) { const int c0 = lane * 8 + 512 * i;
-            float acc[8] = {0.f, 0.f, 0.f, 0.f, 0.f, 0.f, 0.f, 0.f};
-#pragma unroll
-            for (int dt = 0; dt < 3; ++dt) { const int tt = t - 2 + dt;
-                if (tt >= 0) { const bf16* pr = prow - (size_t)(2 - dt) * PW; float gc[8], xa[8];
-                    unpack8(*(const v4u*)(pr + 1024 + c0), gc); unpack8(*(const v4u*)(pr + 2048 + c0), xa);
-#pragma unroll
-                    for (int e = 0; e < 8; ++e) acc[e] += convw[dt * 1024 + c0 + e] * (gc[e] * xa[e]); } }
-            float gb[8], z[8]; unpack8(*(const v4u*)(prow + c0), gb); unpack8(*(const v4u*)(prow + 6144 + c0), z);
-            v4u o; o.x = pk2(gb[0] * acc[0] * z[0], gb[1] * acc[1] * z[1]); o.y = pk2(gb[2] * acc[2] * z[2], gb[3] * acc[3] * z[3]);
-            o.z = pk2(gb[4] * acc[4] * z[4], gb[5] * acc[5] * z[5]); o.w = pk2(gb[6] * acc[6] * z[6], gb[7] * acc[7] * z[7]);
-            *(v4u*)(y + (size_t)it * MW + c0) = o; }
-    }
-}
-
 
 typedef short bf16x8 __attribute__((ext_vector_type(8)));
 typedef float f32x16 __attribute__((ext_vector_type(16)));
@@ -338,7 +262,7 @@
 typedef unsigned v2u __attribute__((ext_vector_type(2)));
 __device__ __forceinline__ unsigned pkbf(float lo, float hi) { const f32x2_t v = {lo, hi}; const bf16x2_t b = __builtin_convertvector(v, bf16x2_t); return __builtin_bit_cast(unsigned, b); }
 constexpr int ATT_KS = 0, ATT_KSTR = 144, ATT_VT = 384 * 144, ATT_VSTR = 776, ATT_BIAS = ATT_VT + 64 * 776;
-__device__ __forceinline__ void attn_mfma(const bf16* proj, bf16* part, float* lse, int TOKG, const float* qgain, const float* kgain, const float* rel_bias,
+__device__ __forceinline__ void attn_mfma(const GAS bf16* proj, GAS bf16* part, GAS float* lse, int TOKG, const GAS float* qgain, const GAS float* kgain, const GAS float* rel_bias,
                                           unsigned char* lds, int tid, int lane, int wave, int bid, int G) {
     LAS unsigned char* L = (LAS unsigned char*)lds;
     const int nunits = (TOKG / SEQ) * 16 * 96;
@@ -360,7 +284,7 @@
         for (int it = 0; it < 6; ++it) {
             const int kk = (tid + 512 * it) >> 3, m = m0 - 128 + kk;
             v4u kw = {0u, 0u, 0u, 0u}, vw = {0u, 0u, 0u, 0u};
-            if (m >= 0) { const bf16* rp = proj + (rowb + ((size_t)m << dsh) + r) * PW + h * 64 + c8 * 8; kw = *(const v4u*)(rp + 4096); vw = *(const v4u*)(rp + 5120); }
+            if (m >= 0) { const GAS bf16* rp = proj + (rowb + ((size_t)m << dsh) + r) * PW + h * 64 + c8 * 8; kw = *(const GAS v4u*)(rp + 4096); vw = *(const GAS v4u*)(rp + 5120); }
             float f[8]; unpack8(kw, f); float ss = 0.f;
 #pragma unroll
             for (int e = 0; e < 8; ++e) ss += f[e] * f[e];
@@ -376,15 +300,15 @@
         }
         const size_t orow = rowb + ((size_t)(m0 + 32 * wave + c) << dsh) + r;
         bf16x8 qf[4];
-        { const bf16* qp = proj + orow * PW + 3072 + h * 64 + 8 * hh; float qv[4][8]; float ss = 0.f;
-#pragma unroll
-            for (int s = 0; s < 4; ++s) { unpack8(*(const v4u*)(qp + 16 * s), qv[s]);
+        { const GAS bf16* qp = proj + orow * PW + 3072 + h * 64 + 8 * hh; float qv[4][8]; float ss = 0.f;
+#pragma unroll
+            for (int s = 0; s < 4; ++s) { unpack8(*(const GAS v4u*)(qp + 16 * s), qv[s]);
 #pragma unroll
                 for (int e = 0; e < 8; ++e) ss += qv[s][e] * qv[s][e]; }
             ss += __shfl_xor(ss, 32);
             const float rs = rsqrtf(ss * (1.f / 64.f) + EPS) * (0.125f * 1.4426950408889634f);
 #pragma unroll
-            for (int s = 0; s < 4; ++s) { const f32x4 g0 = *(const f32x4*)(qgain + 16 * s + 8 * hh), g1 = *(const f32x4*)(qgain + 16 * s + 8 * hh + 4);
+            for (int s = 0; s < 4; ++s) { const f32x4 g0 = *(const GAS f32x4*)(qgain + 16 * s + 8 * hh), g1 = *(const GAS f32x4*)(qgain + 16 * s + 8 * hh + 4);
                 v4u w; w.x = pkbf(qv[s][0] * rs * g0.x, qv[s][1] * rs * g0.y); w.y = pkbf(qv[s][2] * rs * g0.z, qv[s][3] * rs * g0.w);
                 w.z = pkbf(qv[s][4] * rs * g1.x, qv[s][5] * rs * g1.y); w.w = pkbf(qv[s][6] * rs * g1.z, qv[s][7] * rs * g1.w); qf[s] = __builtin_bit_cast(bf16x8, w); } }
         __syncthreads();
@@ -434,237 +358,211 @@
                     v4u vw4; vw4.x = lo.x; vw4.y = lo.y; vw4.z = hi.x; vw4.w = hi.y;
                     o[dt] = __builtin_amdgcn_mfma_f32_32x32x16_bf16(__builtin_bit_cast(bf16x8, vw4), pf, o[dt], 0, 0, 0); } }
         const float inv = 1.f / l;
-        bf16* op = part + ((size_t)p * TOKG + orow) * 1024 + h * 64 + 4 * hh;
+        GAS bf16* op = part + ((size_t)p * TOKG + orow) * 1024 + h * 64 + 4 * hh;
 #pragma unroll
         for (int dt = 0; dt < 2; ++dt)
 #pragma unroll
             for (int g4 = 0; g4 < 4; ++g4) { v2u w; w.x = pkbf(o[dt][4 * g4] * inv, o[dt][4 * g4 + 1] * inv); w.y = pkbf(o[dt][4 * g4 + 2] * inv, o[dt][4 * g4 + 3] * inv);
-                *(v2u*)(op + 32 * dt + 8 * g4) = w; }
+                *(GAS v2u*)(op + 32 * dt + 8 * g4) = w; }
         if (hh == 0) lse[((size_t)p * TOKG + orow) * 16 + h] = mx * 0.6931471805599453f + __logf(l);
     }
 }
-__device__ __forceinline__ void merge_conv(const bf16* proj, const bf16* part, const float* lse, bf16* y, int TOKG, const float* convw, int lane, int gw, int ngw) {
+__device__ __forceinline__ void merge_conv(const GAS bf16* proj, const GAS bf16* part, const GAS float* lse, GAS bf16* y, int TOKG, const GAS float* convw, int lane, int gw, int ngw) {
     for (int it = gw; it < TOKG; it += ngw) {
-        const int t = it & (SEQ - 1); const bf16* prow = proj + (size_t)it * PW;
+        const int t = it & (SEQ - 1); const GAS bf16* prow = proj + (size_t)it * PW;
 #pragma unroll
         for (int i = 0; i < 2; ++i) { const int c0 = lane * 8 + 512 * i;
             float acc[8] = {0.f, 0.f, 0.f, 0.f, 0.f, 0.f, 0.f, 0.f};
 #pragma unroll
             for (int dt = 0; dt < 3; ++dt) { const int tt = t - 2 + dt;
-                if (tt >= 0) { const bf16* pr = prow - (size_t)(2 - dt) * PW; float gc[8], xa[8];
-                    unpack8(*(const v4u*)(pr + 1024 + c0), gc); unpack8(*(const v4u*)(pr + 2048 + c0), xa);
+                if (tt >= 0) { const GAS bf16* pr = prow - (size_t)(2 - dt) * PW; float gc[8], xa[8];
+                    unpack8(*(const GAS v4u*)(pr + 1024 + c0), gc); unpack8(*(const GAS v4u*)(pr + 2048 + c0), xa);
 #pragma unroll
                     for (int e = 0; e < 8; ++e) acc[e] += convw[dt * 1024 + c0 + e] * (gc[e] * xa[e]); } }
-            float gb[8], z[8]; unpack8(*(const v4u*)(prow + c0), gb); unpack8(*(const v4u*)(prow + 6144 + c0), z);
+            float gb[8], z[8]; unpack8(*(const GAS v4u*)(prow + c0), gb); unpack8(*(const GAS v4u*)(prow + 6144 + c0), z);
             v4u o; o.x = pk2(gb[0] * acc[0] * z[0], gb[1] * acc[1] * z[1]); o.y = pk2(gb[2] * acc[2] * z[2], gb[3] * acc[3] * z[3]);
             o.z = pk2(gb[4] * acc[4] * z[4], gb[5] * acc[5] * z[5]); o.w = pk2(gb[6] * acc[6] * z[6], gb[7] * acc[7] * z[7]);
-            *(v4u*)(y + (size_t)it * MW + c0) = o; }
+            *(GAS v4u*)(y + (size_t)it * MW + c0) = o; }
 #pragma unroll
         for (int i = 0; i < 2; ++i) { const int c0 = lane * 8 + 512 * i, h = c0 >> 6;
             const float l0 = lse[((size_t)0 * TOKG + it) * 16 + h], l1 = lse[((size_t)1 * TOKG + it) * 16 + h], l2 = lse[((size_t)2 * TOKG + it) * 16 + h];
             const float mx = fmaxf(l0, fmaxf(l1, l2)); float w0 = __expf(l0 - mx), w1 = __expf(l1 - mx), w2 = __expf(l2 - mx); const float inv = 1.f / (w0 + w1 + w2); w0 *= inv; w1 *= inv; w2 *= inv;
             float a0[8], a1[8], a2[8], z[8];
-            unpack8(*(const v4u*)(part + ((size_t)0 * TOKG + it) * 1024 + c0), a0); unpack8(*(const v4u*)(part + ((size_t)1 * TOKG + it) * 1024 + c0), a1); unpack8(*(const v4u*)(part + ((size_t)2 * TOKG + it) * 1024 + c0), a2);
-            unpack8(*(const v4u*)(prow + 6144 + 1024 + c0), z);
+            unpack8(*(const GAS v4u*)(part + ((size_t)0 * TOKG + it) * 1024 + c0), a0); unpack8(*(const GAS v4u*)(part + ((size_t)1 * TOKG + it) * 1024 + c0), a1); unpack8(*(const GAS v4u*)(part + ((size_t)2 * TOKG + it) * 1024 + c0), a2);
+            unpack8(*(const GAS v4u*)(prow + 6144 + 1024 + c0), z);
             float r[8];
 #pragma unroll
             for (int e = 0; e < 8; ++e) r[e] = (w0 * a0[e] + w1 * a1[e] + w2 * a2[e]) * z[e];
             v4u o; o.x = pk2(r[0], r[1]); o.y = pk2(r[2], r[3]); o.z = pk2(r[4], r[5]); o.w = pk2(r[6], r[7]);
-            *(v4u*)(y + (size_t)it * MW + 1024 + c0) = o; }
-    }
-}
-
-__device__ __forceinline__ void hgrn_scalar(const bf16* proj, bf16* y, int TOKG, const float* ogain, unsigned char* lds, int tid, int lane, int wave, int bid, int G) {
-    float* sq = (float*)lds; float* sf = sq + 4096; float* sk = sf + 4096; float* sv = sk + 4096; float* sop = sv + 4096;
-    const int nseq = (TOKG / SEQ) * 16;
-    const int v = tid & 127, kq = tid >> 7;
-    for (int s = bid; s < nseq; s += G) {
-        const int bl = s >> 4, h = s & 15; const size_t rowb = (size_t)bl * SEQ;
-        float S[32];
-#pragma unroll
-        for (int i = 0; i < 32; ++i) S[i] = 0.f;
-        const float og0 = ogain[h * 128 + lane], og1 = ogain[h * 128 + 64 + lane];
-        for (int t0 = 0; t0 < SEQ; t0 += 32) {
-#pragma unroll
-            for (int i = 0; i < 8; ++i) { const int idx = tid + 512 * i, tt = idx >> 7, col = idx & 127; const bf16* prow = proj + (rowb + t0 + tt) * PW + h * 128 + col;
-                sq[idx] = bf2f(prow[0]); const float f = __expf(bf2f(prow[2048])); sf[idx] = f; sk[idx] = 1.f - f; sv[idx] = bf2f(prow[4096]); }
-            __syncthreads();
-            for (int tt = 0; tt < 32; ++tt) {
-                const float vv = sv[tt * 128 + v]; float acc = 0.f;
-                const f32x4* pf = (const f32x4*)(sf + tt * 128 + kq * 32); const f32x4* pk = (const f32x4*)(sk + tt * 128 + kq * 32); const f32x4* pq = (const f32x4*)(sq + tt * 128 + kq * 32);
-#pragma unroll
-                for (int i4 = 0; i4 < 8; ++i4) { const f32x4 f = pf[i4], k = pk[i4], q = pq[i4];
-#pragma unroll
-                    for (int e = 0; e < 4; ++e) { S[i4 * 4 + e] = f[e] * S[i4 * 4 + e] + k[e] * vv; acc += q[e] * S[i4 * 4 + e]; } }
-                sop[(kq * 32 + tt) * 128 + v] = acc;
-            }
-            __syncthreads();
-#pragma unroll
-            for (int i2 = 0; i2 < 4; ++i2) { const int tt = wave + 8 * i2;
-                float o0 = 0.f, o1 = 0.f;
-#pragma unroll
-                for (int k4 = 0; k4 < 4; ++k4) { o0 += sop[(k4 * 32 + tt) * 128 + lane]; o1 += sop[(k4 * 32 + tt) * 128 + 64 + lane]; }
-                const float rstd = rsqrtf(wave_sum(o0 * o0 + o1 * o1) * (1.f / 128.f) + EPS);
-                const bf16* prow = proj + (rowb + t0 + tt) * PW + 6144 + h * 128;
-                bf16* yr = y + (rowb + t0 + tt) * MW + h * 128;
-                yr[lane] = (bf16)f2bf(o0 * rstd * og0 * bf2f(prow[lane])); yr[64 + lane] = (bf16)f2bf(o1 * rstd * og1 * bf2f(prow[64 + lane])); }
-            __syncthreads();
-        }
-    }
-}
-
+            *(GAS v4u*)(y + (size_t)it * MW + 1024 + c0) = o; }
+    }
+}
 
 typedef float f32x4h __attribute__((ext_vector_type(4)));
 typedef float f32x2h __attribute__((ext_vector_type(2)));
 #define MFMA16(a, b, c) __builtin_amdgcn_mfma_f32_16x16x32_bf16((a), (b), (c), 0, 0, 0)
 constexpr float LOG2E = 1.4426950408889634f;
-constexpr int HS = 144, HQS = 272;
-constexpr int H1_KT = 0, H1_VT = 128 * HS, H1_SEG = 2 * 128 * HS;
-constexpr int H3_QH = 0, H3_QM = 64 * HQS, H3_KM = 2 * 64 * HQS, H3_VT = 3 * 64 * HQS, H3_AM = H3_VT + 128 * HS, H3_SEG = H3_AM + 64 * HS, H3_RED = H3_SEG + 4096;
+constexpr int HS = 144, HQS = 272, RUNC = 16;
+constexpr int H1_KT = 0, H1_VT = 128 * HS, H1_SEG = 2 * 128 * HS, H1_DEC = H1_SEG + 4096;
+constexpr int H3_QH = 0, H3_QM = 64 * HQS, H3_KM = 2 * 64 * HQS, H3_VT = 3 * 64 * HQS, H3_AM = H3_VT + 128 * HS, H3_SEG = H3_AM + 64 * HS, H3_RED = H3_SEG + 4096, H3_KT = H3_RED + 2048, H3_DEC = H3_KT + 128 * HS, H3_SL = H3_DEC + 512;
+static_assert(H3_SL + 128 * HQS <= 150 * 1024, "HGRN LDS map");
 __device__ __forceinline__ float lo16(unsigned w) { return __uint_as_float(w << 16); }
 __device__ __forceinline__ float hi16(unsigned w) { return __uint_as_float(w & 0xffff0000u); }
-__device__ __forceinline__ void hgrn_h1(const bf16* proj, bf16* ST, float* dec, int TOKG, unsigned char* lds, int tid, int lane, int wave, int bid, int G) {
+__device__ __forceinline__ void hgrn_r1(const GAS bf16* proj, GAS float* RU, GAS float* RD, int TOKG, unsigned char* lds, int tid, int lane, int wave, int bid, int G) {
     LAS unsigned char* L = (LAS unsigned char*)lds;
-    LAS float* segtot = (LAS float*)(L + H1_SEG);
-    const int nunits = (TOKG / SEQ) * 16 * 128;
+    LAS float* segtot = (LAS float*)(L + H1_SEG); LAS float* decl = (LAS float*)(L + H1_DEC);
+    const int nruns = (TOKG / SEQ) * 16 * (128 / RUNC);
     const int fr = lane & 15, fq = lane >> 4;
     unsigned rg[8], rv[8];
-#define H1_LOAD(u_) do { const int cch_ = (u_) & 127, seq_ = (u_) >> 7; const unsigned* pb_ = (const unsigned*)(proj + ((size_t)(seq_ >> 4) * SEQ + cch_ * 64 + wave * 8) * PW + (seq_ & 15) * 128) + lane; \
+#define H1_LOAD(u_) do { const int cch_ = (u_) & 127, seq_ = (u_) >> 7; const GAS unsigned* pb_ = (const GAS unsigned*)(proj + ((size_t)(seq_ >> 4) * SEQ + cch_ * 64 + wave * 8) * PW + (seq_ & 15) * 128) + lane; \
         _Pragma("unroll") for (int i = 0; i < 8; ++i) { rg[i] = pb_[(size_t)i * (PW / 2) + 1024]; rv[i] = pb_[(size_t)i * (PW / 2) + 2048]; } } while (0)
-    if (bid < nunits) H1_LOAD(bid);
-    for (int u = bid; u < nunits; u += G) {
-        float gc0[8], gc1[8], kv0[8], kv1[8]; float run0 = 0.f, run1 = 0.f; v4u vv0, vv1;
-#pragma unroll
-        for (int i = 0; i < 8; ++i) { const float g0 = lo16(rg[i]) * LOG2E, g1 = hi16(rg[i]) * LOG2E; run0 += g0; run1 += g1; gc0[i] = run0; gc1[i] = run1;
-            kv0[i] = 1.f - __builtin_amdgcn_exp2f(g0); kv1[i] = 1.f - __builtin_amdgcn_exp2f(g1); }
-        vv0.x = (rv[0] & 0xffffu) | (rv[1] << 16); vv0.y = (rv[2] & 0xffffu) | (rv[3] << 16); vv0.z = (rv[4] & 0xffffu) | (rv[5] << 16); vv0.w = (rv[6] & 0xffffu) | (rv[7] << 16);
-        vv1.x = (rv[0] >> 16) | (rv[1] & 0xffff0000u); vv1.y = (rv[2] >> 16) | (rv[3] & 0xffff0000u); vv1.z = (rv[4] >> 16) | (rv[5] & 0xffff0000u); vv1.w = (rv[6] >> 16) | (rv[7] & 0xffff0000u);
-        if (u + G < nunits) H1_LOAD(u + G);
-        __syncthreads();
-        *(LAS f32x2h*)(segtot + wave * 128 + 2 * lane) = (f32x2h){run0, run1};
-        *(LAS v4u*)(L + H1_VT + (2 * lane) * HS + wave * 16) = vv0; *(LAS v4u*)(L + H1_VT + (2 * lane + 1) * HS + wave * 16) = vv1;
-        __syncthreads();
-        float pre0 = 0.f, pre1 = 0.f, tot0 = 0.f, tot1 = 0.f;
-#pragma unroll
-        for (int s8 = 0; s8 < 8; ++s8) { const f32x2h t = *(const LAS f32x2h*)(segtot + s8 * 128 + 2 * lane); tot0 += t.x; tot1 += t.y; pre0 += (s8 < wave) ? t.x : 0.f; pre1 += (s8 < wave) ? t.y : 0.f; }
-        { v4u a, b; const float e0 = tot0 - pre0, e1 = tot1 - pre1;
-          a.x = pkbf(kv0[0] * __builtin_amdgcn_exp2f(e0 - gc0[0]), kv0[1] * __builtin_amdgcn_exp2f(e0 - gc0[1])); a.y = pkbf(kv0[2] * __builtin_amdgcn_exp2f(e0 - gc0[2]), kv0[3] * __builtin_amdgcn_exp2f(e0 - gc0[3]));
-          a.z = pkbf(kv0[4] * __builtin_amdgcn_exp2f(e0 - gc0[4]), kv0[5] * __builtin_amdgcn_exp2f(e0 - gc0[5])); a.w = pkbf(kv0[6] * __builtin_amdgcn_exp2f(e0 - gc0[6]), kv0[7] * __builtin_amdgcn_exp2f(e0 - gc0[7]));
-          b.x = pkbf(kv1[0] * __builtin_amdgcn_exp2f(e1 - gc1[0]), kv1[1] * __builtin_amdgcn_exp2f(e1 - gc1[1])); b.y = pkbf(kv1[2] * __builtin_amdgcn_exp2f(e1 - gc1[2]), kv1[3] * __builtin_amdgcn_exp2f(e1 - gc1[3]));
-          b.z = pkbf(kv1[4] * __builtin_amdgcn_exp2f(e1 - gc1[4]), kv1[5] * __builtin_amdgcn_exp2f(e1 - gc1[5])); b.w = pkbf(kv1[6] * __builtin_amdgcn_exp2f(e1 - gc1[6]), kv1[7] * __builtin_amdgcn_exp2f(e1 - gc1[7]));
-          *(LAS v4u*)(L + H1_KT + (2 * lane) * HS + wave * 16) = a; *(LAS v4u*)(L + H1_KT + (2 * lane + 1) * HS + wave * 16) = b; }
-        if (wave == 0) *(f32x2h*)(dec + (size_t)u * 128 + 2 * lane) = (f32x2h){__builtin_amdgcn_exp2f(tot0), __builtin_amdgcn_exp2f(tot1)};
-        __syncthreads();
+    for (int run = bid; run < nruns; run += G) {
+        const int u0 = run * RUNC;
+        H1_LOAD(u0);
         f32x4h acc[8];
 #pragma unroll
         for (int nk = 0; nk < 8; ++nk) acc[nk] = (f32x4h){0.f, 0.f, 0.f, 0.f};
-        bf16x8 vf[2];
-#pragma unroll
-        for (int ks = 0; ks < 2; ++ks) vf[ks] = *(const LAS bf16x8*)(L + H1_VT + (16 * wave + fr) * HS + (32 * ks + 8 * fq) * 2);
-#pragma unroll
-        for (int nk = 0; nk < 8; ++nk)
-#pragma unroll
-            for (int ks = 0; ks < 2; ++ks) { const bf16x8 kf = *(const LAS bf16x8*)(L + H1_KT + (16 * nk + fr) * HS + (32 * ks + 8 * fq) * 2); acc[nk] = MFMA16(kf, vf[ks], acc[nk]); }
-        bf16* sp = ST + (size_t)u * 16384 + (16 * wave + fr) * 128 + 4 * fq;
-#pragma unroll
-        for (int nk = 0; nk < 8; ++nk) { v2u w; w.x = pkbf(acc[nk][0], acc[nk][1]); w.y = pkbf(acc[nk][2], acc[nk][3]); *(v2u*)(sp + 16 * nk) = w; }
+        float sum0 = 0.f, sum1 = 0.f;
+        for (int ci = 0; ci < RUNC; ++ci) {
+            const int u = u0 + ci;
+            float gc0[8], gc1[8], kv0[8], kv1[8]; float run0 = 0.f, run1 = 0.f; v4u vv0, vv1;
+#pragma unroll
+            for (int i = 0; i < 8; ++i) { const float g0 = lo16(rg[i]) * LOG2E, g1 = hi16(rg[i]) * LOG2E; run0 += g0; run1 += g1; gc0[i] = run0; gc1[i] = run1;
+                kv0[i] = 1.f - __builtin_amdgcn_exp2f(g0); kv1[i] = 1.f - __builtin_amdgcn_exp2f(g1); }
+            vv0.x = (rv[0] & 0xffffu) | (rv[1] << 16); vv0.y = (rv[2] & 0xffffu) | (rv[3] << 16); vv0.z = (rv[4] & 0xffffu) | (rv[5] << 16); vv0.w = (rv[6] & 0xffffu) | (rv[7] << 16);
+            vv1.x = (rv[0] >> 16) | (rv[1] & 0xffff0000u); vv1.y = (rv[2] >> 16) | (rv[3] & 0xffff0000u); vv1.z = (rv[4] >> 16) | (rv[5] & 0xffff0000u); vv1.w = (rv[6] >> 16) | (rv[7] & 0xffff0000u);
+            if (ci + 1 < RUNC) H1_LOAD(u + 1);
+            __syncthreads();
+            *(LAS f32x2h*)(segtot + wave * 128 + 2 * lane) = (f32x2h){run0, run1};
+            *(LAS v4u*)(L + H1_VT + (2 * lane) * HS + wave * 16) = vv0; *(LAS v4u*)(L + H1_VT + (2 * lane + 1) * HS + wave * 16) = vv1;
+            __syncthreads();
+            float pre0 = 0.f, pre1 = 0.f, tot0 = 0.f, tot1 = 0.f;
+#pragma unroll
+            for (int s8 = 0; s8 < 8; ++s8) { const f32x2h t = *(const LAS f32x2h*)(segtot + s8 * 128 + 2 * lane); tot0 += t.x; tot1 += t.y; pre0 += (s8 < wave) ? t.x : 0.f; pre1 += (s8 < wave) ? t.y : 0.f; }
+            { v4u a, b; const float e0 = tot0 - pre0, e1 = tot1 - pre1;
+              a.x = pkbf(kv0[0] * __builtin_amdgcn_exp2f(e0 - gc0[0]), kv0[1] * __builtin_amdgcn_exp2f(e0 - gc0[1])); a.y = pkbf(kv0[2] * __builtin_amdgcn_exp2f(e0 - gc0[2]), kv0[3] * __builtin_amdgcn_exp2f(e0 - gc0[3]));
+              a.z = pkbf(kv0[4] * __builtin_amdgcn_exp2f(e0 - gc0[4]), kv0[5] * __builtin_amdgcn_exp2f(e0 - gc0[5])); a.w = pkbf(kv0[6] * __builtin_amdgcn_exp2f(e0 - gc0[6]), kv0[7] * __builtin_amdgcn_exp2f(e0 - gc0[7]));
+              b.x = pkbf(kv1[0] * __builtin_amdgcn_exp2f(e1 - gc1[0]), kv1[1] * __builtin_amdgcn_exp2f(e1 - gc1[1])); b.y = pkbf(kv1[2] * __builtin_amdgcn_exp2f(e1 - gc1[2]), kv1[3] * __builtin_amdgcn_exp2f(e1 - gc1[3]));
+              b.z = pkbf(kv1[4] * __builtin_amdgcn_exp2f(e1 - gc1[4]), kv1[5] * __builtin_amdgcn_exp2f(e1 - gc1[5])); b.w = pkbf(kv1[6] * __builtin_amdgcn_exp2f(e1 - gc1[6]), kv1[7] * __builtin_amdgcn_exp2f(e1 - gc1[7]));
+              *(LAS v4u*)(L + H1_KT + (2 * lane) * HS + wave * 16) = a; *(LAS v4u*)(L + H1_KT + (2 * lane + 1) * HS + wave * 16) = b; }
+            sum0 += tot0; sum1 += tot1;
+            if (wave == 0) *(LAS f32x2h*)(decl + 2 * lane) = (f32x2h){__builtin_amdgcn_exp2f(tot0), __builtin_amdgcn_exp2f(tot1)};
+            __syncthreads();
+            bf16x8 vf[2];
+#pragma unroll
+            for (int ks = 0; ks < 2; ++ks) vf[ks] = *(const LAS bf16x8*)(L + H1_VT + (16 * wave + fr) * HS + (32 * ks + 8 * fq) * 2);
+#pragma unroll
+            for (int nk = 0; nk < 8; ++nk) { const f32x4h dk = *(const LAS f32x4h*)(decl + 16 * nk + 4 * fq); acc[nk] = acc[nk] * dk;
+#pragma unroll
+                for (int ks = 0; ks < 2; ++ks) { const bf16x8 kf = *(const LAS bf16x8*)(L + H1_KT + (16 * nk + fr) * HS + (32 * ks + 8 * fq) * 2); acc[nk] = MFMA16(kf, vf[ks], acc[nk]); } }
+        }
+        GAS float* sp = RU + (size_t)run * 16384 + (16 * wave + fr) * 128 + 4 * fq;
+#pragma unroll
+        for (int nk = 0; nk < 8; ++nk) *(GAS f32x4h*)(sp + 16 * nk) = acc[nk];
+        if (wave == 0) *(GAS f32x2h*)(RD + (size_t)run * 128 + 2 * lane) = (f32x2h){__builtin_amdgcn_exp2f(sum0), __builtin_amdgcn_exp2f(sum1)};
     }
 #undef H1_LOAD
 }
-__device__ __forceinline__ void hgrn_h2(bf16* ST, const float* dec, int TOKG, int tid, int bid, int G) {
-    const int nitems = (TOKG / SEQ) * 16 * 4096;
-    for (int item = bid * 512 + tid; item < nitems; item += G * 512) {
-        const int seq = item >> 12, rem = item & 4095;
-        bf16* p = ST + (size_t)seq * (128 * 16384) + rem * 4;
-        const float* dp = dec + (size_t)seq * (128 * 128) + (rem & 31) * 4;
-        f32x4 S = {0.f, 0.f, 0.f, 0.f};
-        for (int c0 = 0; c0 < 128; c0 += 8) {
-            v2u uw[8]; f32x4 dv[8];
-#pragma unroll
-            for (int i = 0; i < 8; ++i) { uw[i] = *(const v2u*)(p + (size_t)(c0 + i) * 16384); dv[i] = *(const f32x4*)(dp + (c0 + i) * 128); }
-#pragma unroll
-            for (int i = 0; i < 8; ++i) { v2u o; o.x = pkbf(S.x, S.y); o.y = pkbf(S.z, S.w); *(v2u*)(p + (size_t)(c0 + i) * 16384) = o;
-                S.x = S.x * dv[i].x + lo16(uw[i].x); S.y = S.y * dv[i].y + hi16(uw[i].x); S.z = S.z * dv[i].z + lo16(uw[i].y); S.w = S.w * dv[i].w + hi16(uw[i].y); }
-        }
-    }
-}
-__device__ __forceinline__ void hgrn_h3(const bf16* proj, const bf16* ST, bf16* y, int TOKG, const float* ogain, unsigned char* lds, int tid, int lane, int wave, int bid, int G) {
+__device__ __forceinline__ void hgrn_r3(const GAS bf16* proj, const GAS float* RU, const GAS float* RD, GAS bf16* y, int TOKG, const GAS float* ogain, unsigned char* lds, int tid, int lane, int wave, int bid, int G) {
     LAS unsigned char* L = (LAS unsigned char*)lds;
-    LAS float* segtot = (LAS float*)(L + H3_SEG); LAS float* red = (LAS float*)(L + H3_RED);
-    const int nunits = (TOKG / SEQ) * 16 * 128;
+    LAS float* segtot = (LAS float*)(L + H3_SEG); LAS float* red = (LAS float*)(L + H3_RED); LAS float* decl = (LAS float*)(L + H3_DEC);
+    const int nruns = (TOKG / SEQ) * 16 * (128 / RUNC);
     const int fr = lane & 15, fq = lane >> 4;
     unsigned rq[8], rg[8], rv[8];
-#define H3_LOAD(u_) do { const int cch_ = (u_) & 127, seq_ = (u_) >> 7; const unsigned* pb_ = (const unsigned*)(proj + ((size_t)(seq_ >> 4) * SEQ + cch_ * 64 + wave * 8) * PW + (seq_ & 15) * 128) + lane; \
+#define H3_LOAD(u_) do { const int cch_ = (u_) & 127, seq_ = (u_) >> 7; const GAS unsigned* pb_ = (const GAS unsigned*)(proj + ((size_t)(seq_ >> 4) * SEQ + cch_ * 64 + wave * 8) * PW + (seq_ & 15) * 128) + lane; \
         _Pragma("unroll") for (int i = 0; i < 8; ++i) { rq[i] = pb_[(size_t)i * (PW / 2)]; rg[i] = pb_[(size_t)i * (PW / 2) + 1024]; rv[i] = pb_[(size_t)i * (PW / 2) + 2048]; } } while (0)
-    if (bid < nunits) H3_LOAD(bid);
-    for (int u = bid; u < nunits; u += G) {
-        const int cch = u & 127, seq = u >> 7, h = seq & 15, bl = seq >> 4;
-        const size_t rowc = (size_t)bl * SEQ + cch * 64;
+    for (int run = bid; run < nruns; run += G) {
+        const int u0 = run * RUNC, seq = run / (128 / RUNC), rr = run - seq * (128 / RUNC), h = seq & 15, bl = seq >> 4;
+        H3_LOAD(u0);
         const int v0 = 16 * wave + 4 * fq;
-        bf16x8 sf[4]; v2u zw[4];
-        { const bf16* sp = ST + (size_t)u * 16384 + (16 * wave + fr) * 128 + 8 * fq;
-#pragma unroll
-          for (int ks = 0; ks < 4; ++ks) sf[ks] = *(const bf16x8*)(sp + 32 * ks);
-#pragma unroll
-          for (int t2 = 0; t2 < 4; ++t2) zw[t2] = *(const v2u*)(proj + (rowc + 16 * t2 + fr) * PW + 6144 + h * 128 + v0); }
-        float gc0[8], gc1[8], kv0[8], kv1[8], qv0[8], qv1[8]; float run0 = 0.f, run1 = 0.f; v4u vv0, vv1;
-#pragma unroll
-        for (int i = 0; i < 8; ++i) { const float g0 = lo16(rg[i]) * LOG2E, g1 = hi16(rg[i]) * LOG2E; run0 += g0; run1 += g1; gc0[i] = run0; gc1[i] = run1;
-            kv0[i] = 1.f - __builtin_amdgcn_exp2f(g0); kv1[i] = 1.f - __builtin_amdgcn_exp2f(g1); qv0[i] = lo16(rq[i]); qv1[i] = hi16(rq[i]); }
-        vv0.x = (rv[0] & 0xffffu) | (rv[1] << 16); vv0.y = (rv[2] & 0xffffu) | (rv[3] << 16); vv0.z = (rv[4] & 0xffffu) | (rv[5] << 16); vv0.w = (rv[6] & 0xffffu) | (rv[7] << 16);
-        vv1.x = (rv[0] >> 16) | (rv[1] & 0xffff0000u); vv1.y = (rv[2] >> 16) | (rv[3] & 0xffff0000u); vv1.z = (rv[4] >> 16) | (rv[5] & 0xffff0000u); vv1.w = (rv[6] >> 16) | (rv[7] & 0xffff0000u);
-        if (u + G < nunits) H3_LOAD(u + G);
-        __syncthreads();
-        *(LAS f32x2h*)(segtot + wave * 128 + 2 * lane) = (f32x2h){run0, run1};
-        *(LAS v4u*)(L + H3_VT + (2 * lane) * HS + wave * 16) = vv0; *(LAS v4u*)(L + H3_VT + (2 * lane + 1) * HS + wave * 16) = vv1;
-        __syncthreads();
-        { float pre0 = 0.f, pre1 = 0.f, gr0 = 0.f, gr1 = 0.f;
-#pragma unroll
-          for (int s8 = 0; s8 < 8; ++s8) { const f32x2h t = *(const LAS f32x2h*)(segtot + s8 * 128 + 2 * lane); pre0 += (s8 < wave) ? t.x : 0.f; pre1 += (s8 < wave) ? t.y : 0.f; if (s8 < 4) { gr0 += t.x; gr1 += t.y; } }
-#pragma unroll
-          for (int i = 0; i < 8; ++i) { const float c0 = pre0 + gc0[i], c1 = pre1 + gc1[i]; const int s = wave * 8 + i;
-              *(LAS unsigned*)(L + H3_QH + s * HQS + lane * 4) = pkbf(qv0[i] * __builtin_amdgcn_exp2f(c0), qv1[i] * __builtin_amdgcn_exp2f(c1));
-              *(LAS unsigned*)(L + H3_QM + s * HQS + lane * 4) = pkbf(qv0[i] * __builtin_amdgcn_exp2f(fminf(c0 - gr0, 115.f)), qv1[i] * __builtin_amdgcn_exp2f(fminf(c1 - gr1, 115.f)));
-              *(LAS unsigned*)(L + H3_KM + s * HQS + lane * 4) = pkbf(kv0[i] * __builtin_amdgcn_exp2f(fminf(gr0 - c0, 115.f)), kv1[i] * __builtin_amdgcn_exp2f(fminf(gr1 - c1, 115.f))); } }
-        __syncthreads();
-        { const int tt = wave >> 1;
-#pragma unroll
-          for (int ss2 = 0; ss2 < 2; ++ss2) { const int ss = 2 * (wave & 1) + ss2; f32x4h a = {0.f, 0.f, 0.f, 0.f};
-              if (ss <= tt) {
-#pragma unroll
-                  for (int ks = 0; ks < 4; ++ks) { const bf16x8 kmf = *(const LAS bf16x8*)(L + H3_KM + (16 * ss + fr) * HQS + (32 * ks + 8 * fq) * 2);
-                      const bf16x8 qmf = *(const LAS bf16x8*)(L + H3_QM + (16 * tt + fr) * HQS + (32 * ks + 8 * fq) * 2); a = MFMA16(kmf, qmf, a); } }
-              const int t = 16 * tt + fr, s0 = 16 * ss + 4 * fq;
-              v2u w; w.x = pkbf(s0 <= t ? a[0] : 0.f, s0 + 1 <= t ? a[1] : 0.f); w.y = pkbf(s0 + 2 <= t ? a[2] : 0.f, s0 + 3 <= t ? a[3] : 0.f);
-              *(LAS v2u*)(L + H3_AM + t * HS + s0 * 2) = w; } }
-        __syncthreads();
-        f32x4h acc[4];
-#pragma unroll
-        for (int t2 = 0; t2 < 4; ++t2) acc[t2] = (f32x4h){0.f, 0.f, 0.f, 0.f};
-#pragma unroll
-        for (int t2 = 0; t2 < 4; ++t2)
-#pragma unroll
-            for (int ks = 0; ks < 4; ++ks) { const bf16x8 qf = *(const LAS bf16x8*)(L + H3_QH + (16 * t2 + fr) * HQS + (32 * ks + 8 * fq) * 2); acc[t2] = MFMA16(sf[ks], qf, acc[t2]); }
-        bf16x8 vf[2];
-#pragma unroll
-        for (int ks = 0; ks < 2; ++ks) vf[ks] = *(const LAS bf16x8*)(L + H3_VT + (16 * wave + fr) * HS + (32 * ks + 8 * fq) * 2);
-#pragma unroll
-        for (int t2 = 0; t2 < 4; ++t2)
-#pragma unroll
-            for (int ks = 0; ks < 2; ++ks) { const bf16x8 af = *(const LAS bf16x8*)(L + H3_AM + (16 * t2 + fr) * HS + (32 * ks + 8 * fq) * 2); acc[t2] = MFMA16(vf[ks], af, acc[t2]); }
-#pragma unroll
-        for (int t2 = 0; t2 < 4; ++t2) { float ss = acc[t2][0] * acc[t2][0] + acc[t2][1] * acc[t2][1] + acc[t2][2] * acc[t2][2] + acc[t2][3] * acc[t2][3];
-            ss += __shfl_xor(ss, 16); ss += __shfl_xor(ss, 32); if (fq == 0) red[wave * 64 + 16 * t2 + fr] = ss; }
-        __syncthreads();
-        const f32x4 og = *(const f32x4*)(ogain + h * 128 + v0);
-#pragma unroll
-        for (int t2 = 0; t2 < 4; ++t2) { const int t = 16 * t2 + fr; float tot = 0.f;
-#pragma unroll
-            for (int w8 = 0; w8 < 8; ++w8) tot += red[w8 * 64 + t];
-            const float rstd = rsqrtf(tot * (1.f / 128.f) + EPS);
-            v2u w; w.x = pkbf(acc[t2][0] * rstd * og.x * lo16(zw[t2].x), acc[t2][1] * rstd * og.y * hi16(zw[t2].x));
-            w.y = pkbf(acc[t2][2] * rstd * og.z * lo16(zw[t2].y), acc[t2][3] * rstd * og.w * hi16(zw[t2].y));
-            *(v2u*)(y + (rowc + t) * MW + h * 128 + v0) = w; }
+        const f32x4 og = *(const GAS f32x4*)(ogain + h * 128 + v0);
+        f32x4h Sm[8];
+#pragma unroll
+        for (int nk = 0; nk < 8; ++nk) Sm[nk] = (f32x4h){0.f, 0.f, 0.f, 0.f};
+        for (int r2 = 0; r2 < rr; ++r2) { const int rn = run - rr + r2;
+            const GAS float* up = RU + (size_t)rn * 16384 + (16 * wave + fr) * 128 + 4 * fq; const GAS float* dp = RD + (size_t)rn * 128 + 4 * fq;
+#pragma unroll
+            for (int nk = 0; nk < 8; ++nk) { const f32x4h uu = *(const GAS f32x4h*)(up + 16 * nk), dd = *(const GAS f32x4h*)(dp + 16 * nk); Sm[nk] = Sm[nk] * dd + uu; } }
+        for (int ci = 0; ci < RUNC; ++ci) {
+            const int u = u0 + ci, cch = u & 127;
+            const size_t rowc = (size_t)bl * SEQ + cch * 64;
+            v2u zw[4];
+#pragma unroll
+            for (int t2 = 0; t2 < 4; ++t2) zw[t2] = *(const GAS v2u*)(proj + (rowc + 16 * t2 + fr) * PW + 6144 + h * 128 + v0);
+            bf16x8 sf[4];
+            { LAS unsigned char* sl = L + H3_SL + (16 * wave + fr) * HQS;
+#pragma unroll
+              for (int nk = 0; nk < 8; ++nk) { v2u w; w.x = pkbf(Sm[nk][0], Sm[nk][1]); w.y = pkbf(Sm[nk][2], Sm[nk][3]); *(LAS v2u*)(sl + (16 * nk + 4 * fq) * 2) = w; }
+#pragma unroll
+              for (int ks = 0; ks < 4; ++ks) sf[ks] = *(const LAS bf16x8*)(sl + (32 * ks + 8 * fq) * 2); }
+            float gc0[8], gc1[8], kv0[8], kv1[8], qv0[8], qv1[8]; float run0 = 0.f, run1 = 0.f; v4u vv0, vv1;
+#pragma unroll
+            for (int i = 0; i < 8; ++i) { const float g0 = lo16(rg[i]) * LOG2E, g1 = hi16(rg[i]) * LOG2E; run0 += g0; run1 += g1; gc0[i] = run0; gc1[i] = run1;
+                kv0[i] = 1.f - __builtin_amdgcn_exp2f(g0); kv1[i] = 1.f - __builtin_amdgcn_exp2f(g1); qv0[i] = lo16(rq[i]); qv1[i] = hi16(rq[i]); }
+            vv0.x = (rv[0] & 0xffffu) | (rv[1] << 16); vv0.y = (rv[2] & 0xffffu) | (rv[3] << 16); vv0.z = (rv[4] & 0xffffu) | (rv[5] << 16); vv0.w = (rv[6] & 0xffffu) | (rv[7] << 16);
+            vv1.x = (rv[0] >> 16) | (rv[1] & 0xffff0000u); vv1.y = (rv[2] >> 16) | (rv[3] & 0xffff0000u); vv1.z = (rv[4] >> 16) | (rv[5] & 0xffff0000u); vv1.w = (rv[6] >> 16) | (rv[7] & 0xffff0000u);
+            if (ci + 1 < RUNC) H3_LOAD(u + 1);
+            *(LAS f32x2h*)(segtot + wave * 128 + 2 * lane) = (f32x2h){run0, run1};
+            *(LAS v4u*)(L + H3_VT + (2 * lane) * HS + wave * 16) = vv0; *(LAS v4u*)(L + H3_VT + (2 * lane + 1) * HS + wave * 16) = vv1;
+            __syncthreads();
+            { float pre0 = 0.f, pre1 = 0.f, gr0 = 0.f, gr1 = 0.f, tot0 = 0.f, tot1 = 0.f;
+#pragma unroll
+              for (int s8 = 0; s8 < 8; ++s8) { const f32x2h t = *(const LAS f32x2h*)(segtot + s8 * 128 + 2 * lane); tot0 += t.x; tot1 += t.y; pre0 += (s8 < wave) ? t.x : 0.f; pre1 += (s8 < wave) ? t.y : 0.f; if (s8 < 4) { gr0 += t.x; gr1 += t.y; } }
+              unsigned kw0[4], kw1[4];
+#pragma unroll
+              for (int i = 0; i < 8; ++i) { const float c0 = pre0 + gc0[i], c1 = pre1 + gc1[i]; const int s = wave * 8 + i;
+                  *(LAS unsigned*)(L + H3_QH + s * HQS + lane * 4) = pkbf(qv0[i] * __builtin_amdgcn_exp2f(c0), qv1[i] * __builtin_amdgcn_exp2f(c1));
+                  *(LAS unsigned*)(L + H3_QM + s * HQS + lane * 4) = pkbf(qv0[i] * __builtin_amdgcn_exp2f(fminf(c0 - gr0, 115.f)), qv1[i] * __builtin_amdgcn_exp2f(fminf(c1 - gr1, 115.f)));
+                  *(LAS unsigned*)(L + H3_KM + s * HQS + lane * 4) = pkbf(kv0[i] * __builtin_amdgcn_exp2f(fminf(gr0 - c0, 115.f)), kv1[i] * __builtin_amdgcn_exp2f(fminf(gr1 - c1, 115.f)));
+                  kv0[i] = kv0[i] * __builtin_amdgcn_exp2f(tot0 - c0); kv1[i] = kv1[i] * __builtin_amdgcn_exp2f(tot1 - c1); }
+#pragma unroll
+              for (int i = 0; i < 4; ++i) { kw0[i] = pkbf(kv0[2 * i], kv0[2 * i + 1]); kw1[i] = pkbf(kv1[2 * i], kv1[2 * i + 1]); }
+              { v4u a, b; a.x = kw0[0]; a.y = kw0[1]; a.z = kw0[2]; a.w = kw0[3]; b.x = kw1[0]; b.y = kw1[1]; b.z = kw1[2]; b.w = kw1[3];
+                *(LAS v4u*)(L + H3_KT + (2 * lane) * HS + wave * 16) = a; *(LAS v4u*)(L + H3_KT + (2 * lane + 1) * HS + wave * 16) = b; }
+              if (wave == 0) *(LAS f32x2h*)(decl + 2 * lane) = (f32x2h){__builtin_amdgcn_exp2f(tot0), __builtin_amdgcn_exp2f(tot1)}; }
+            __syncthreads();
+            { const int tt = wave >> 1;
+#pragma unroll
+              for (int ss2 = 0; ss2 < 2; ++ss2) { const int ss = 2 * (wave & 1) + ss2; f32x4h a = {0.f, 0.f, 0.f, 0.f};
+                  if (ss <= tt) {
+#pragma unroll
+                      for (int ks = 0; ks < 4; ++ks) { const bf16x8 kmf = *(const LAS bf16x8*)(L + H3_KM + (16 * ss + fr) * HQS + (32 * ks + 8 * fq) * 2);
+                          const bf16x8 qmf = *(const LAS bf16x8*)(L + H3_QM + (16 * tt + fr) * HQS + (32 * ks + 8 * fq) * 2); a = MFMA16(kmf, qmf, a); } }
+                  const int t = 16 * tt + fr, s0 = 16 * ss + 4 * fq;
+                  v2u w; w.x = pkbf(s0 <= t ? a[0] : 0.f, s0 + 1 <= t ? a[1] : 0.f); w.y = pkbf(s0 + 2 <= t ? a[2] : 0.f, s0 + 3 <= t ? a[3] : 0.f);
+                  *(LAS v2u*)(L + H3_AM + t * HS + s0 * 2) = w; } }
+            f32x4h acc[4];
+#pragma unroll
+            for (int t2 = 0; t2 < 4; ++t2) acc[t2] = (f32x4h){0.f, 0.f, 0.f, 0.f};
+#pragma unroll
+            for (int t2 = 0; t2 < 4; ++t2)
+#pragma unroll
+                for (int ks = 0; ks < 4; ++ks) { const bf16x8 qf = *(const LAS bf16x8*)(L + H3_QH + (16 * t2 + fr) * HQS + (32 * ks + 8 * fq) * 2); acc[t2] = MFMA16(sf[ks], qf, acc[t2]); }
+            bf16x8 vf[2];
+#pragma unroll
+            for (int ks = 0; ks < 2; ++ks) vf[ks] = *(const LAS bf16x8*)(L + H3_VT + (16 * wave + fr) * HS + (32 * ks + 8 * fq) * 2);
+#pragma unroll
+            for (int nk = 0; nk < 8; ++nk) { const f32x4h dk = *(const LAS f32x4h*)(decl + 16 * nk + 4 * fq); Sm[nk] = Sm[nk] * dk;
+#pragma unroll
+                for (int ks = 0; ks < 2; ++ks) { const bf16x8 kf = *(const LAS bf16x8*)(L + H3_KT + (16 * nk + fr) * HS + (32 * ks + 8 * fq) * 2); Sm[nk] = MFMA16(kf, vf[ks], Sm[nk]); } }
+            __syncthreads();
+#pragma unroll
+            for (int t2 = 0; t2 < 4; ++t2)
+#pragma unroll
+                for (int ks = 0; ks < 2; ++ks) { const bf16x8 af = *(const LAS bf16x8*)(L + H3_AM + (16 * t2 + fr) * HS + (32 * ks + 8 * fq) * 2); acc[t2] = MFMA16(vf[ks], af, acc[t2]); }
+#pragma unroll
+            for (int t2 = 0; t2 < 4; ++t2) { float ss = acc[t2][0] * acc[t2][0] + acc[t2][1] * acc[t2][1] + acc[t2][2] * acc[t2][2] + acc[t2][3] * acc[t2][3];
+                ss += __shfl_xor(ss, 16); ss += __shfl_xor(ss, 32); if (fq == 0) red[wave * 64 + 16 * t2 + fr] = ss; }
+            __syncthreads();
+#pragma unroll
+            for (int t2 = 0; t2 < 4; ++t2) { const int t = 16 * t2 + fr; float tot = 0.f;
+#pragma unroll
+                for (int w8 = 0; w8 < 8; ++w8) tot += red[w8 * 64 + t];
+                const float rstd = rsqrtf(tot * (1.f / 128.f) + EPS);
+                v2u w; w.x = pkbf(acc[t2][0] * rstd * og.x * lo16(zw[t2].x), acc[t2][1] * rstd * og.y * hi16(zw[t2].x));
+                w.y = pkbf(acc[t2][2] * rstd * og.z * lo16(zw[t2].y), acc[t2][3] * rstd * og.w * hi16(zw[t2].y));
+                *(GAS v2u*)(y + (rowc + t) * MW + h * 128 + v0) = w; }
+        }
     }
 #undef H3_LOAD
 }
@@ -740,21 +638,21 @@
 __device__ __forceinline__ unsigned long long ldptr(LAS unsigned long long* tab, int i) { asm volatile("" ::: "memory"); const unsigned long long v = tab[i];
     const unsigned lo = __builtin_amdgcn_readfirstlane((unsigned)v), hi = __builtin_amdgcn_readfirstlane((unsigned)(v >> 32)); return ((unsigned long long)hi << 32) | lo; }
 struct Args { const float* in[13]; float* out; unsigned char* ws; int ngroups; int pad; };
-struct Ctx { int layer, g, NG, TOKG, j, even, tid, lane, wave, G, bid, gw, ngw; unsigned char* wsb; bf16 *Wt_in, *Wt_out, *proj, *ybuf, *xn; float* lbtab; size_t row0; };
+struct Ctx { int layer, g, NG, TOKG, j, even, tid, lane, wave, G, bid, gw, ngw; GAS unsigned char* wsb; GAS bf16 *Wt_in, *Wt_out, *proj, *ybuf, *xn; GAS float* lbtab; size_t row0; };
 __device__ __forceinline__ Ctx load_ctx(LAS unsigned long long* ptab) {
     Ctx c; const int step = (int)ldptr(ptab, 16); c.NG = (int)ldptr(ptab, 15); c.layer = step / c.NG; c.g = step - c.layer * c.NG; c.TOKG = NTOK / c.NG; c.j = c.layer >> 1; c.even = !(c.layer & 1);
     int tid_raw = threadIdx.x; asm volatile("" : "+v"(tid_raw)); c.tid = tid_raw; c.lane = c.tid & 63; c.wave = __builtin_amdgcn_readfirstlane(c.tid >> 6);
     c.G = gridDim.x; c.bid = blockIdx.x; c.gw = c.bid * 8 + c.wave; c.ngw = c.G * 8;
-    c.wsb = (unsigned char*)ldptr(ptab, 14);
-    c.Wt_in = (bf16*)(c.wsb + WS_WIN); c.Wt_out = (bf16*)(c.wsb + WS_WOUT); c.lbtab = (float*)(c.wsb + WS_MISC); c.proj = (bf16*)(c.wsb + WS_PROJ);
-    c.ybuf = (bf16*)(c.wsb + WS_PROJ + (size_t)c.TOKG * (PW * 2)); c.xn = (bf16*)(c.wsb + WS_PROJ + (size_t)c.TOKG * (PW * 2 + MW * 2));
+    c.wsb = (GAS unsigned char*)ldptr(ptab, 14);
+    c.Wt_in = (GAS bf16*)(c.wsb + WS_WIN); c.Wt_out = (GAS bf16*)(c.wsb + WS_WOUT); c.lbtab = (GAS float*)(c.wsb + WS_MISC); c.proj = (GAS bf16*)(c.wsb + WS_PROJ);
+    c.ybuf = (GAS bf16*)(c.wsb + WS_PROJ + (size_t)c.TOKG * (PW * 2)); c.xn = (GAS bf16*)(c.wsb + WS_PROJ + (size_t)c.TOKG * (PW * 2 + MW * 2));
     c.row0 = (size_t)c.g * c.TOKG; return c;
 }
-#define ARGP(i) ((const float*)ldptr(ptab, (i)))
+#define ARGP(i) ((const GAS float*)ldptr(ptab, (i)))
 __global__ void __launch_bounds__(512, 2) fwd(Args a) {
     extern __shared__ __attribute__((aligned(16))) unsigned char lds[];
     cg::grid_group grid = cg::this_grid();
-    LAS unsigned long long* ptab = (LAS unsigned long long*)((LAS unsigned char*)lds + 131072 + 1024);
+    LAS unsigned long long* ptab = (LAS unsigned long long*)((LAS unsigned char*)lds + PTAB_OFF);
     if (threadIdx.x == 0) {
 #pragma unroll
         for (int i = 0; i < 13; ++i) ptab[i] = (unsigned long long)a.in[i];
@@ -767,52 +665,47 @@
         {
             const Ctx c = load_ctx(ptab);
             if (c.g == 0) {
-                const float* w_in = (c.even ? ARGP(2) : ARGP(9)) + (size_t)c.j * D * PW;
-                const float* ln = (c.even ? ARGP(1) : ARGP(8)) + (size_t)c.j * D;
-                const float* w_out = (c.even ? ARGP(6) : ARGP(12)) + (size_t)c.j * MW * D;
+                const GAS float* w_in = (c.even ? ARGP(2) : ARGP(9)) + (size_t)c.j * D * PW;
+                const GAS float* ln = (c.even ? ARGP(1) : ARGP(8)) + (size_t)c.j * D;
+                const GAS float* w_out = (c.even ? ARGP(6) : ARGP(12)) + (size_t)c.j * MW * D;
                 LAS float* scr = (LAS float*)((LAS unsigned char*)lds + c.wave * 16384);
                 constexpr int I_IN = (D / 64) * (PW / 32), I_OUT = (MW / 64) * (D / 32);
                 for (int it = c.gw; it < I_IN + I_OUT; it += c.ngw) {
                     if (it < I_IN) transpose_item(w_in, D, PW, ln, c.Wt_in, scr, it, c.lane);
                     else transpose_item(w_out, MW, D, nullptr, c.Wt_out, scr, it - I_IN, c.lane);
                 }
-                if (!c.even && c.bid == 0) { const float* lbp = ARGP(10);
+                if (!c.even && c.bid == 0) { const GAS float* lbp = ARGP(10);
                     for (int col = c.tid; col < 2048; col += 512) c.lbtab[col] = (c.j == 0) ? 0.f : 1.f / (1.f + expf(lbp[col] - lbp[2048 + col])); }
             }
-            const float* xsrc = (c.layer == 0) ? ARGP(0) : ARGP(13);
+            const GAS float* xsrc = (c.layer == 0) ? ARGP(0) : ARGP(13);
             norm_rows(xsrc + c.row0 * D, c.xn, c.TOKG, c.gw, c.ngw, c.lane);
         }
         if ((int)ldptr(ptab, 16) == 0) grid.sync(); else GSYNC();
         {
             const Ctx c = load_ctx(ptab);
-            pg8::Gemm gm{c.xn, c.Wt_in, c.TOKG, PW, D}; pg8::StaticOrder S; S.init(c.TOKG, PW, c.G, c.bid); EpiProj E{c.proj, c.even ? 0 : 1, c.lbtab};
+            pg8::Gemm gm{(const pg8::bf16_t*)c.xn, (const pg8::bf16_t*)c.Wt_in, c.TOKG, PW, D}; pg8::StaticOrder S; S.init(c.TOKG, PW, c.G, c.bid); EpiProj E{c.proj, c.even ? 0 : 1, c.lbtab};
             pg8::gemm_phase<EpiProj, pg8::StaticOrder, true, true>((PG8_LAS unsigned char*)lds, gm, S, E);
         }
         GSYNC();
         {
             const Ctx c = load_ctx(ptab);
             if (c.even) {
-                attn_mfma(c.proj, c.xn, (float*)(c.xn + (size_t)c.TOKG * 3072), c.TOKG, ARGP(4) + c.j * 64, ARGP(5) + c.j * 64, ARGP(7), lds, c.tid, c.lane, c.wave, c.bid, c.G);
+                attn_mfma(c.proj, c.xn, (GAS float*)(c.xn + (size_t)c.TOKG * 3072), c.TOKG, ARGP(4) + c.j * 64, ARGP(5) + c.j * 64, ARGP(7), lds, c.tid, c.lane, c.wave, c.bid, c.G);
             } else {
-                hgrn_h1(c.proj, c.xn, (float*)(c.wsb + WS_MISC + MiB), c.TOKG, lds, c.tid, c.lane, c.wave, c.bid, c.G);
+                hgrn_r1(c.proj, (GAS float*)c.xn, (GAS float*)(c.wsb + WS_MISC + MiB), c.TOKG, lds, c.tid, c.lane, c.wave, c.bid, c.G);
             }
         }
         GSYNC();
         {
             const Ctx c = load_ctx(ptab);
-            if (c.even) merge_conv(c.proj, c.xn, (const float*)(c.xn + (size_t)c.TOKG * 3072), c.ybuf, c.TOKG, ARGP(3) + c.j * 3 * 1024, c.lane, c.gw, c.ngw);
-            else hgrn_h2(c.xn, (const float*)(c.wsb + WS_MISC + MiB), c.TOKG, c.tid, c.bid, c.G);
+            if (c.even) merge_conv(c.proj, c.xn, (const GAS float*)(c.xn + (size_t)c.TOKG * 3072), c.ybuf, c.TOKG, ARGP(3) + c.j * 3 * 1024, c.lane, c.gw, c.ngw);
+            else hgrn_r3(c.proj, (const GAS float*)c.xn, (const GAS float*)(c.wsb + WS_MISC + MiB), c.ybuf, c.TOKG, ARGP(11) + c.j * MW, lds, c.tid, c.lane, c.wave, c.bid, c.G);
         }
         GSYNC();
         {
             const Ctx c = load_ctx(ptab);
-            if (!c.even) hgrn_h3(c.proj, c.xn, c.ybuf, c.TOKG, ARGP(11) + c.j * MW, lds, c.tid, c.lane, c.wave, c.bid, c.G);
-        }
-        GSYNC();
-        {
-            const Ctx c = load_ctx(ptab);
-            const float* xsrc = (c.layer == 0) ? ARGP(0) : ARGP(13);
-            pg8::Gemm gm{c.ybuf, c.Wt_out, c.TOKG, D, MW}; pg8::StaticOrder S; S.init(c.TOKG, D, c.G, c.bid); EpiRes E{xsrc + c.row0 * D, (float*)ARGP(13) + c.row0 * D};
+            const GAS float* xsrc = (c.layer == 0) ? ARGP(0) : ARGP(13);
+            pg8::Gemm gm{(const pg8::bf16_t*)c.ybuf, (const pg8::bf16_t*)c.Wt_out, c.TOKG, D, MW}; pg8::StaticOrder S; S.init(c.TOKG, D, c.G, c.bid); EpiRes E{xsrc + c.row0 * D, (GAS float*)ARGP(13) + c.row0 * D};
             pg8::gemm_phase<EpiRes, pg8::StaticOrder, true, true>((PG8_LAS unsigned char*)lds, gm, S, E);
         }
         GSYNC();
```

After: 4.958 ms. 1.09x faster.
